# Kernel tuning notes

Hardware: AMD Instinct MI355X
Metric: run time of the kernel (lower is better)

Reference implementation:

```python
"""Interleaved hybrid streaming-encoder trunk, DEPTH = 4 layers.

Layer i uses token mixer (i mod 3): 0 = Conformer convolution module,
1 = forgetting attention (FoX), 2 = S5 diagonal complex state-space layer.
Each layer: h <- h + W_out( mixer(W_in RMSNorm(h)) * SiLU(gate) ), where the
single input projection of the layer also emits the SiLU gate path (Mamba-style
widened branch) and there is no separate channel mixer.

Input  x: (BATCH, SEQ, D_MODEL) float32
Output  : (BATCH, SEQ, D_MODEL)
"""
import math
import jax, jax.numpy as jnp
from jax import lax

D_MODEL = 1024
BATCH = 8
SEQ = 2048
DEPTH = 4

N_MIXERS = 3
Q_BLOCK = 128
RMS_EPS = 1e-6
LN_EPS = 1e-5
CONV_WIDTH = D_MODEL
CONV_K = 31
FOX_HEAD_DIM = 64
FOX_HEADS = D_MODEL // FOX_HEAD_DIM
FOX_WIDTH = FOX_HEADS * FOX_HEAD_DIM
SSM_WIDTH = D_MODEL
SSM_GROUP = 16
SSM_GROUPS = SSM_WIDTH // SSM_GROUP
SSM_STATE = 64
DT_MIN = 1e-3
DT_MAX = 1e-1

N_CONV_LAYERS = len(range(0, DEPTH, N_MIXERS))
N_FOX_LAYERS = len(range(1, DEPTH, N_MIXERS))
N_SSM_LAYERS = len(range(2, DEPTH, N_MIXERS))


def rms_norm(x, g):
    xf = x.astype(jnp.float32)
    y = xf * lax.rsqrt(jnp.mean(xf * xf, axis=-1, keepdims=True) + RMS_EPS)
    return (y * g.astype(jnp.float32)).astype(x.dtype)


def head_rms(x, g):
    xf = x.astype(jnp.float32)
    return xf * lax.rsqrt(jnp.mean(xf * xf, axis=-1, keepdims=True) + RMS_EPS) * g.astype(jnp.float32)


def conv_mixer(h, w_in, conv_w, conv_b, ln_g, ln_b, w_out):
    z = h @ w_in
    a, b, gate = jnp.split(z, 3, axis=-1)
    u = a * jax.nn.sigmoid(b)
    u = lax.conv_general_dilated(
        u, conv_w[:, None, :], window_strides=(1,), padding=[(CONV_K - 1, 0)],
        dimension_numbers=("NWC", "WIO", "NWC"), feature_group_count=CONV_WIDTH,
    ) + conv_b
    uf = u.astype(jnp.float32)
    mu = jnp.mean(uf, axis=-1, keepdims=True)
    var = jnp.mean(jnp.square(uf - mu), axis=-1, keepdims=True)
    uf = (uf - mu) * lax.rsqrt(var + LN_EPS) * ln_g.astype(jnp.float32) + ln_b.astype(jnp.float32)
    u = jax.nn.silu(uf).astype(h.dtype) * jax.nn.silu(gate)
    return u @ w_out


def fox_mixer(h, w_in, f_bias, q_g, k_g, w_out):
    bsz, seq, _ = h.shape
    z = h @ w_in
    q, k, v, gate, f_logit = jnp.split(
        z, [FOX_WIDTH, 2 * FOX_WIDTH, 3 * FOX_WIDTH, 4 * FOX_WIDTH], axis=-1)
    shp = (bsz, seq, FOX_HEADS, FOX_HEAD_DIM)
    q = head_rms(q.reshape(shp), q_g)
    k = head_rms(k.reshape(shp), k_g)
    v = v.reshape(shp).astype(jnp.float32)
    log_f = jax.nn.log_sigmoid(f_logit.astype(jnp.float32) + f_bias.astype(jnp.float32))
    cum = jnp.cumsum(log_f, axis=1).transpose(0, 2, 1)
    scale = 1.0 / math.sqrt(FOX_HEAD_DIM)
    outs = []
    for blk in range(seq // Q_BLOCK):
        q0 = blk * Q_BLOCK
        q1 = q0 + Q_BLOCK
        s = jnp.einsum("bqhd,bkhd->bhqk", q[:, q0:q1], k[:, :q1]) * scale
        decay = cum[:, :, q0:q1, None] - cum[:, :, None, :q1]
        causal = jnp.arange(q0, q1)[:, None] >= jnp.arange(q1)[None, :]
        s = jnp.where(causal, s + decay, -jnp.inf)
        p = jax.nn.softmax(s, axis=-1)
        outs.append(jnp.einsum("bhqk,bkhd->bqhd", p, v[:, :q1]))
    o = jnp.concatenate(outs, axis=1).reshape(bsz, seq, FOX_WIDTH).astype(h.dtype)
    o = o * jax.nn.silu(gate)
    return o @ w_out


def _complex_affine_combine(e1, e2):
    a1r, a1i, b1r, b1i = e1
    a2r, a2i, b2r, b2i = e2
    ar = a2r * a1r - a2i * a1i
    ai = a2r * a1i + a2i * a1r
    br = a2r * b1r - a2i * b1i + b2r
    bi = a2r * b1i + a2i * b1r + b2i
    return (ar, ai, br, bi)


def ssm_mixer(h, w_in, log_dt, a_re, a_im, b_re, b_im, c_re, c_im, d_skip, w_glu, b_glu, w_out):
    bsz, seq, _ = h.shape
    f32 = jnp.float32
    z = h @ w_in
    u, gate = jnp.split(z, 2, axis=-1)
    uf = u.astype(f32)
    a_re = a_re.astype(f32)
    a_im = a_im.astype(f32)
    dt = jnp.exp(log_dt.astype(f32))[:, None]
    mag = jnp.exp(a_re * dt)
    ang = a_im * dt
    abar_re = mag * jnp.cos(ang)
    abar_im = mag * jnp.sin(ang)
    den = a_re * a_re + a_im * a_im
    nr = abar_re - 1.0
    ni = abar_im
    zr = ((nr * a_re + ni * a_im) / den)[..., None]
    zi = ((ni * a_re - nr * a_im) / den)[..., None]
    b_re = b_re.astype(f32)
    b_im = b_im.astype(f32)
    bb_re = zr * b_re - zi * b_im
    bb_im = zr * b_im + zi * b_re
    ug = uf.reshape(bsz, seq, SSM_GROUPS, SSM_GROUP)
    bu_re = jnp.einsum("bsgc,gpc->sbgp", ug, bb_re)
    bu_im = jnp.einsum("bsgc,gpc->sbgp", ug, bb_im)
    ar_t = jnp.broadcast_to(abar_re, (seq, 1, SSM_GROUPS, SSM_STATE))
    ai_t = jnp.broadcast_to(abar_im, (seq, 1, SSM_GROUPS, SSM_STATE))
    _, _, xr, xi = lax.associative_scan(
        _complex_affine_combine, (ar_t, ai_t, bu_re, bu_im), axis=0)
    y = (jnp.einsum("sbgp,gcp->bsgc", xr, c_re.astype(f32))
         - jnp.einsum("sbgp,gcp->bsgc", xi, c_im.astype(f32)))
    y = y.reshape(bsz, seq, SSM_WIDTH) + d_skip.astype(f32) * uf
    g = jax.nn.gelu(y)
    y = g * jax.nn.sigmoid(g @ w_glu.astype(f32) + b_glu.astype(f32))
    y = y.astype(h.dtype) * jax.nn.silu(gate)
    return y @ w_out


def setup_inputs(seed: int = 0) -> dict:
    key = jax.random.key(seed)
    ks = jax.random.split(key, 32)
    nrm = jax.random.normal
    D = D_MODEL
    x = nrm(ks[0], (BATCH, SEQ, D), jnp.float32)
    norm_g = 1.0 + 0.02 * nrm(ks[1], (DEPTH, D), jnp.float32)
    a_w_in = nrm(ks[2], (N_CONV_LAYERS, D, 3 * CONV_WIDTH), jnp.float32) * D ** -0.5
    a_conv_w = nrm(ks[3], (N_CONV_LAYERS, CONV_K, CONV_WIDTH), jnp.float32) * CONV_K ** -0.5
    a_conv_b = 0.02 * nrm(ks[4], (N_CONV_LAYERS, CONV_WIDTH), jnp.float32)
    a_ln_g = 1.0 + 0.02 * nrm(ks[5], (N_CONV_LAYERS, CONV_WIDTH), jnp.float32)
    a_ln_b = 0.02 * nrm(ks[6], (N_CONV_LAYERS, CONV_WIDTH), jnp.float32)
    a_w_out = nrm(ks[7], (N_CONV_LAYERS, CONV_WIDTH, D), jnp.float32) * CONV_WIDTH ** -0.5
    b_w_in = nrm(ks[8], (N_FOX_LAYERS, D, 4 * FOX_WIDTH + FOX_HEADS), jnp.float32) * D ** -0.5
    b_f_bias = jax.random.uniform(ks[9], (N_FOX_LAYERS, FOX_HEADS), jnp.float32, 1.0, 5.0)
    b_q_norm = 1.0 + 0.02 * nrm(ks[10], (N_FOX_LAYERS, FOX_HEAD_DIM), jnp.float32)
    b_k_norm = 1.0 + 0.02 * nrm(ks[11], (N_FOX_LAYERS, FOX_HEAD_DIM), jnp.float32)
    b_w_out = nrm(ks[12], (N_FOX_LAYERS, FOX_WIDTH, D), jnp.float32) * FOX_WIDTH ** -0.5
    G, P, Cg = SSM_GROUPS, SSM_STATE, SSM_GROUP
    c_w_in = nrm(ks[13], (N_SSM_LAYERS, D, 2 * SSM_WIDTH), jnp.float32) * D ** -0.5
    c_log_dt = jax.random.uniform(ks[14], (N_SSM_LAYERS, G), jnp.float32,
                                  math.log(DT_MIN), math.log(DT_MAX))
    c_a_re = -0.5 + 0.01 * nrm(ks[15], (N_SSM_LAYERS, G, P), jnp.float32)
    c_a_im = (jnp.pi * jnp.arange(P, dtype=jnp.float32))[None, None, :] \
        + 0.01 * nrm(ks[16], (N_SSM_LAYERS, G, P), jnp.float32)
    c_b_re = nrm(ks[17], (N_SSM_LAYERS, G, P, Cg), jnp.float32) * (2 * Cg) ** -0.5
    c_b_im = nrm(ks[18], (N_SSM_LAYERS, G, P, Cg), jnp.float32) * (2 * Cg) ** -0.5
    c_c_re = nrm(ks[19], (N_SSM_LAYERS, G, Cg, P), jnp.float32) * 0.5
    c_c_im = nrm(ks[20], (N_SSM_LAYERS, G, Cg, P), jnp.float32) * 0.5
    c_d = nrm(ks[21], (N_SSM_LAYERS, SSM_WIDTH), jnp.float32)
    c_w_glu = nrm(ks[22], (N_SSM_LAYERS, SSM_WIDTH, SSM_WIDTH), jnp.float32) * SSM_WIDTH ** -0.5
    c_b_glu = 0.02 * nrm(ks[23], (N_SSM_LAYERS, SSM_WIDTH), jnp.float32)
    c_w_out = nrm(ks[24], (N_SSM_LAYERS, SSM_WIDTH, D), jnp.float32) * SSM_WIDTH ** -0.5
    return {
        "x": x, "norm_g": norm_g,
        "a_w_in": a_w_in, "a_conv_w": a_conv_w, "a_conv_b": a_conv_b,
        "a_ln_g": a_ln_g, "a_ln_b": a_ln_b, "a_w_out": a_w_out,
        "b_w_in": b_w_in, "b_f_bias": b_f_bias, "b_q_norm": b_q_norm,
        "b_k_norm": b_k_norm, "b_w_out": b_w_out,
        "c_w_in": c_w_in, "c_log_dt": c_log_dt, "c_a_re": c_a_re, "c_a_im": c_a_im,
        "c_b_re": c_b_re, "c_b_im": c_b_im, "c_c_re": c_c_re, "c_c_im": c_c_im,
        "c_d": c_d, "c_w_glu": c_w_glu, "c_b_glu": c_b_glu, "c_w_out": c_w_out,
    }


def reference(x, norm_g,
              a_w_in, a_conv_w, a_conv_b, a_ln_g, a_ln_b, a_w_out,
              b_w_in, b_f_bias, b_q_norm, b_k_norm, b_w_out,
              c_w_in, c_log_dt, c_a_re, c_a_im, c_b_re, c_b_im, c_c_re, c_c_im,
              c_d, c_w_glu, c_b_glu, c_w_out):
    h = x
    for layer in range(DEPTH):
        kind = layer % N_MIXERS
        j = layer // N_MIXERS
        hn = rms_norm(h, norm_g[layer])
        if kind == 0:
            y = conv_mixer(hn, a_w_in[j], a_conv_w[j], a_conv_b[j], a_ln_g[j], a_ln_b[j], a_w_out[j])
        elif kind == 1:
            y = fox_mixer(hn, b_w_in[j], b_f_bias[j], b_q_norm[j], b_k_norm[j], b_w_out[j])
        else:
            y = ssm_mixer(hn, c_w_in[j], c_log_dt[j], c_a_re[j], c_a_im[j], c_b_re[j], c_b_im[j],
                          c_c_re[j], c_c_im[j], c_d[j], c_w_glu[j], c_b_glu[j], c_w_out[j])
        h = h + y
    return h
```

## Files before the change

### kernel.hip

```cpp
#include <hip/hip_runtime.h>
#include <hip/hip_cooperative_groups.h>
#include <cstdio>
#include <cstdint>
#include <cmath>
namespace cg = cooperative_groups;

constexpr int BATCH = 8, SEQ = 2048, DMODEL = 1024, MTOK = BATCH * SEQ;
constexpr int CONV_K = 31, NHEADS = 16, HDIM = 64, NGRP = 64, NST = 64, CGRP = 16;
constexpr float RMS_EPS = 1e-6f, LN_EPS = 1e-5f, LOG2E = 1.4426950408889634f;

namespace pg8 {
#define PG8_LAS __attribute__((address_space(3)))
typedef unsigned short bf16_t;
typedef short bf16x8 __attribute__((ext_vector_type(8)));
typedef float f32x4 __attribute__((ext_vector_type(4)));
typedef unsigned u32x4 __attribute__((ext_vector_type(4)));
constexpr int BM = 256, BK = 64, HALF = 128, HTB = HALF * BK * 2  , STAGE_BYTES = 8 * HTB, NXCD = 8, WGM = 8;

__host__ __device__ __forceinline__ int lds_byte(int r, int c) { const int st = (r >> 4) * 2 + (c >> 5), rr = r & 15, cc = c & 31, ob = rr * 64 + cc * 2; return st * 1024 + (ob ^ (((ob >> 9) & 1) << 5)); }
__host__ __device__ __forceinline__ void stage_rc(int b, int& R, int& C) { const int st = b / 1024, sb = b % 1024, swz = sb ^ (((sb >> 9) & 1) << 5); R = (st >> 1) * 16 + swz / 64; C = (st & 1) * 32 + (swz % 64) / 2; }
__host__ __device__ __forceinline__ int perm32(int rho) { const int n = rho >> 4, i = rho & 15; return 8 * (i >> 2) + 4 * n + (i & 3); }

struct Unit { int pm, pn; };
struct Gemm { const bf16_t* A; const bf16_t* Bt; int M, N, K; };

struct StaticOrder {
    int nM, nN, nwg, G, c;
    __host__ __device__ void init(int M, int N, int G_, int c_) { nM = M / BM; nN = N / BM; nwg = nM * nN; G = G_; c = c_; }
    __host__ __device__ bool next(int i, Unit& u) const {
        const long L = (long)i * G + c; if (L >= nwg) return false;
        int wgid = (int)L; { const int q = nwg / NXCD, r = nwg % NXCD, xcd = wgid % NXCD, off = wgid / NXCD; wgid = (xcd < r ? xcd * (q + 1) : r * (q + 1) + (xcd - r) * q) + off; }
        const int nig = WGM * nN, gid = wgid / nig, fm = gid * WGM, gsz = (nM - fm) < WGM ? (nM - fm) : WGM;
        u.pm = fm + ((wgid % nig) % gsz); u.pn = (wgid % nig) / gsz; return true;
    }
    __device__ __forceinline__ void a_ready(const Unit&) const {}
    __device__ __forceinline__ void done(const Unit&) const {}
};
__device__ __forceinline__ unsigned cvt_pk_bf16(float lo, float hi) { unsigned r; asm volatile("v_cvt_pk_bf16_f32 %0, %1, %2" : "=v"(r) : "v"(lo), "v"(hi)); return r; }
typedef float f32x2 __attribute__((ext_vector_type(2)));
typedef unsigned u32x2 __attribute__((ext_vector_type(2)));
__device__ __forceinline__ float sigm(float x) { return __builtin_amdgcn_rcpf(1.0f + __builtin_amdgcn_exp2f(-1.4426950408889634f * x)); }
__device__ __forceinline__ float silu(float x) { return x * sigm(x); }
__device__ __forceinline__ float bflo(unsigned w) { return __uint_as_float(w << 16); }
__device__ __forceinline__ float bfhi(unsigned w) { return __uint_as_float(w & 0xffff0000u); }
__device__ __forceinline__ void row_scales(float (&sc)[2][4], const float* P, int row0, int fq) {
#pragma unroll
    for (int ai = 0; ai < 2; ++ai)
#pragma unroll
        for (int m = 0; m < 4; ++m) { const f32x4 p = *(const f32x4*)(P + (size_t)(row0 + ai * HALF + m * 16) * 16 + 4 * fq);
            float s = (p[0] + p[1]) + (p[2] + p[3]); s += __shfl_xor(s, 16); s += __shfl_xor(s, 32);
            sc[ai][m] = rsqrtf(s * (1.0f / 1024.0f) + 1e-6f); }
}
struct EpiConvIn {
    static constexpr bool PERM = true, AFTER_DRAIN = false;
    const float* P; bf16_t* U; bf16_t* SG;
    __device__ __forceinline__ void operator()(const f32x4 (&acc)[2][2][4][2], const Unit& u, int wr, int wc, int fr, int fq) const {
        const int row0 = u.pm * BM + wr * 64 + fr; float sc[2][4]; row_scales(sc, P, row0, fq);
        if (u.pn < 8) {
            bf16_t* base = U + u.pn * 128 + wc * 32 + 8 * fq;
#pragma unroll
            for (int ai = 0; ai < 2; ++ai)
#pragma unroll
                for (int m = 0; m < 4; ++m) { const float s = sc[ai][m];
                    const f32x4 a0 = acc[ai][0][m][0] * s, a1 = acc[ai][0][m][1] * s, b0 = acc[ai][1][m][0] * s, b1 = acc[ai][1][m][1] * s; u32x4 w;
                    w.x = cvt_pk_bf16(a0[0] * sigm(b0[0]), a0[1] * sigm(b0[1])); w.y = cvt_pk_bf16(a0[2] * sigm(b0[2]), a0[3] * sigm(b0[3]));
                    w.z = cvt_pk_bf16(a1[0] * sigm(b1[0]), a1[1] * sigm(b1[1])); w.w = cvt_pk_bf16(a1[2] * sigm(b1[2]), a1[3] * sigm(b1[3]));
                    *(u32x4*)(base + (size_t)(row0 + ai * HALF + m * 16) * 1024) = w; }
        } else {
            bf16_t* base = SG + (u.pn - 8) * 256 + wc * 32 + 8 * fq;
#pragma unroll
            for (int ai = 0; ai < 2; ++ai)
#pragma unroll
                for (int m = 0; m < 4; ++m) { const float s = sc[ai][m];
#pragma unroll
                    for (int bj = 0; bj < 2; ++bj) { const f32x4 v0 = acc[ai][bj][m][0] * s, v1 = acc[ai][bj][m][1] * s; u32x4 w;
                        w.x = cvt_pk_bf16(silu(v0[0]), silu(v0[1])); w.y = cvt_pk_bf16(silu(v0[2]), silu(v0[3])); w.z = cvt_pk_bf16(silu(v1[0]), silu(v1[1])); w.w = cvt_pk_bf16(silu(v1[2]), silu(v1[3]));
                        *(u32x4*)(base + (size_t)(row0 + ai * HALF + m * 16) * 1024 + bj * HALF) = w; } }
        }
    }
};
struct EpiFoxIn {
    static constexpr bool PERM = true, AFTER_DRAIN = false;
    const float* P; bf16_t* Q; bf16_t* K; bf16_t* V; bf16_t* SG; const float* qg; const float* kg;
    __device__ __forceinline__ void operator()(const f32x4 (&acc)[2][2][4][2], const Unit& u, int wr, int wc, int fr, int fq) const {
        const int row0 = u.pm * BM + wr * 64 + fr; float sc[2][4]; row_scales(sc, P, row0, fq);
        const int sec = u.pn >> 2, colb = (4 * (u.pn & 3) + wc) * 64 + 8 * fq;
        if (sec < 2) {
            const float* g = sec == 0 ? qg : kg; bf16_t* dst = (sec == 0 ? Q : K) + colb; const float post = sec == 0 ? 0.125f * 1.4426950408889634f : 1.0f;
            f32x4 gv[2][2];
#pragma unroll
            for (int bj = 0; bj < 2; ++bj)
#pragma unroll
                for (int n = 0; n < 2; ++n) gv[bj][n] = *(const f32x4*)(g + 32 * bj + 8 * fq + 4 * n);
#pragma unroll
            for (int ai = 0; ai < 2; ++ai)
#pragma unroll
                for (int m = 0; m < 4; ++m) { const float s = sc[ai][m]; f32x4 x[2][2]; float ss = 0.f;
#pragma unroll
                    for (int bj = 0; bj < 2; ++bj)
#pragma unroll
                        for (int n = 0; n < 2; ++n) { x[bj][n] = acc[ai][bj][m][n] * s; ss += (x[bj][n][0] * x[bj][n][0] + x[bj][n][1] * x[bj][n][1]) + (x[bj][n][2] * x[bj][n][2] + x[bj][n][3] * x[bj][n][3]); }
                    ss += __shfl_xor(ss, 16); ss += __shfl_xor(ss, 32);
                    const float r = rsqrtf(ss * (1.0f / 64.0f) + 1e-6f) * post;
#pragma unroll
                    for (int bj = 0; bj < 2; ++bj) { const f32x4 y0 = x[bj][0] * gv[bj][0] * r, y1 = x[bj][1] * gv[bj][1] * r; u32x4 w;
                        w.x = cvt_pk_bf16(y0[0], y0[1]); w.y = cvt_pk_bf16(y0[2], y0[3]); w.z = cvt_pk_bf16(y1[0], y1[1]); w.w = cvt_pk_bf16(y1[2], y1[3]);
                        *(u32x4*)(dst + (size_t)(row0 + ai * HALF + m * 16) * 1024 + 32 * bj) = w; } }
        } else {
            bf16_t* dst = (sec == 2 ? V : SG) + colb;
#pragma unroll
            for (int ai = 0; ai < 2; ++ai)
#pragma unroll
                for (int m = 0; m < 4; ++m) { const float s = sc[ai][m];
#pragma unroll
                    for (int bj = 0; bj < 2; ++bj) { f32x4 v0 = acc[ai][bj][m][0] * s, v1 = acc[ai][bj][m][1] * s;
                        if (sec == 3) { v0 = (f32x4){silu(v0[0]), silu(v0[1]), silu(v0[2]), silu(v0[3])}; v1 = (f32x4){silu(v1[0]), silu(v1[1]), silu(v1[2]), silu(v1[3])}; }
                        u32x4 w; w.x = cvt_pk_bf16(v0[0], v0[1]); w.y = cvt_pk_bf16(v0[2], v0[3]); w.z = cvt_pk_bf16(v1[0], v1[1]); w.w = cvt_pk_bf16(v1[2], v1[3]);
                        *(u32x4*)(dst + (size_t)(row0 + ai * HALF + m * 16) * 1024 + 32 * bj) = w; } }
        }
    }
};
struct EpiSsmIn {
    static constexpr bool PERM = true, AFTER_DRAIN = false;
    const float* P; bf16_t* U; bf16_t* SG;
    __device__ __forceinline__ void operator()(const f32x4 (&acc)[2][2][4][2], const Unit& u, int wr, int wc, int fr, int fq) const {
        const int row0 = u.pm * BM + wr * 64 + fr; float sc[2][4]; row_scales(sc, P, row0, fq);
        const bool gate = u.pn >= 4; bf16_t* dst = (gate ? SG : U) + (u.pn & 3) * 256 + wc * 32 + 8 * fq;
#pragma unroll
        for (int ai = 0; ai < 2; ++ai)
#pragma unroll
            for (int m = 0; m < 4; ++m) { const float s = sc[ai][m];
#pragma unroll
                for (int bj = 0; bj < 2; ++bj) { f32x4 v0 = acc[ai][bj][m][0] * s, v1 = acc[ai][bj][m][1] * s;
                    if (gate) { v0 = (f32x4){silu(v0[0]), silu(v0[1]), silu(v0[2]), silu(v0[3])}; v1 = (f32x4){silu(v1[0]), silu(v1[1]), silu(v1[2]), silu(v1[3])}; }
                    u32x4 w; w.x = cvt_pk_bf16(v0[0], v0[1]); w.y = cvt_pk_bf16(v0[2], v0[3]); w.z = cvt_pk_bf16(v1[0], v1[1]); w.w = cvt_pk_bf16(v1[2], v1[3]);
                    *(u32x4*)(dst + (size_t)(row0 + ai * HALF + m * 16) * 1024 + bj * HALF) = w; } }
    }
};
struct EpiOut {
    static constexpr bool PERM = true, AFTER_DRAIN = false;
    bf16_t* hb; float* P; float* out; int last;
    __device__ __forceinline__ void operator()(const f32x4 (&acc)[2][2][4][2], const Unit& u, int wr, int wc, int fr, int fq) const {
        const int row0 = u.pm * BM + wr * 64 + fr, col0 = u.pn * BM + wc * 32 + 8 * fq;
#pragma unroll
        for (int ai = 0; ai < 2; ++ai)
#pragma unroll
            for (int m = 0; m < 4; ++m) { const int row = row0 + ai * HALF + m * 16; float ss = 0.f;
#pragma unroll
                for (int bj = 0; bj < 2; ++bj) { const size_t off = (size_t)row * 1024 + col0 + bj * HALF;
                    const u32x4 r = *(const u32x4*)(hb + off);
                    const f32x4 h0 = (f32x4){bflo(r.x), bfhi(r.x), bflo(r.y), bfhi(r.y)} + acc[ai][bj][m][0], h1 = (f32x4){bflo(r.z), bfhi(r.z), bflo(r.w), bfhi(r.w)} + acc[ai][bj][m][1];
                    if (last) { __builtin_nontemporal_store(h0, (f32x4*)(out + off)); __builtin_nontemporal_store(h1, (f32x4*)(out + off + 4)); }
                    else { ss += ((h0[0] * h0[0] + h0[1] * h0[1]) + (h0[2] * h0[2] + h0[3] * h0[3])) + ((h1[0] * h1[0] + h1[1] * h1[1]) + (h1[2] * h1[2] + h1[3] * h1[3]));
                        u32x4 w; w.x = cvt_pk_bf16(h0[0], h0[1]); w.y = cvt_pk_bf16(h0[2], h0[3]); w.z = cvt_pk_bf16(h1[0], h1[1]); w.w = cvt_pk_bf16(h1[2], h1[3]); *(u32x4*)(hb + off) = w; } }
                if (!last) { ss += __shfl_xor(ss, 16); ss += __shfl_xor(ss, 32); if (fq == 0) P[(size_t)row * 16 + 4 * u.pn + wc] = ss; } }
    }
};
struct EpiGlu {
    static constexpr bool PERM = true, AFTER_DRAIN = false;
    const bf16_t* G; const bf16_t* SG; const float* bias; bf16_t* Y;
    __device__ __forceinline__ void operator()(const f32x4 (&acc)[2][2][4][2], const Unit& u, int wr, int wc, int fr, int fq) const {
        const int row0 = u.pm * BM + wr * 64 + fr, col0 = u.pn * BM + wc * 32 + 8 * fq;
        f32x4 bv[2][2];
#pragma unroll
        for (int bj = 0; bj < 2; ++bj)
#pragma unroll
            for (int n = 0; n < 2; ++n) bv[bj][n] = *(const f32x4*)(bias + col0 + bj * HALF + 4 * n);
#pragma unroll
        for (int ai = 0; ai < 2; ++ai)
#pragma unroll
            for (int m = 0; m < 4; ++m)
#pragma unroll
                for (int bj = 0; bj < 2; ++bj) { const size_t off = (size_t)(row0 + ai * HALF + m * 16) * 1024 + col0 + bj * HALF;
                    const u32x4 gq = *(const u32x4*)(G + off), sq = *(const u32x4*)(SG + off);
                    const f32x4 t0 = acc[ai][bj][m][0] + bv[bj][0], t1 = acc[ai][bj][m][1] + bv[bj][1]; u32x4 w;
                    w.x = cvt_pk_bf16(bflo(gq.x) * sigm(t0[0]) * bflo(sq.x), bfhi(gq.x) * sigm(t0[1]) * bfhi(sq.x));
                    w.y = cvt_pk_bf16(bflo(gq.y) * sigm(t0[2]) * bflo(sq.y), bfhi(gq.y) * sigm(t0[3]) * bfhi(sq.y));
                    w.z = cvt_pk_bf16(bflo(gq.z) * sigm(t1[0]) * bflo(sq.z), bfhi(gq.z) * sigm(t1[1]) * bfhi(sq.z));
                    w.w = cvt_pk_bf16(bflo(gq.w) * sigm(t1[2]) * bflo(sq.w), bfhi(gq.w) * sigm(t1[3]) * bfhi(sq.w));
                    *(u32x4*)(Y + off) = w; }
    }
};

template <class Epi, class Sched, bool ALIGN_EPI = false, bool SP2 = false>
__device__ __forceinline__ void gemm_phase(PG8_LAS unsigned char* lds, const Gemm g, const Sched& S, const Epi& E, const int tid) {
    const int wid = __builtin_amdgcn_readfirstlane(tid >> 6), lane = tid & 63, wr = wid >> 2, wc = wid & 3, fr = lane & 15, fq = lane >> 4;
    const int K = g.K, nt = K / BK;
    unsigned voffA[2], voffB[2];
#pragma unroll
    for (int i = 0; i < 2; ++i) { int R, C; stage_rc(tid * 16 + i * 8192, R, C); const int Rb = Epi::PERM ? ((R & ~31) + perm32(R & 31)) : R;
        voffA[i] = (unsigned)(R * K + C) * 2u; voffB[i] = (unsigned)(Rb * K + C) * 2u; }
    const size_t kstep = (size_t)(BK * 2);
    const size_t hstep = (size_t)HALF * K * 2;
    const size_t tstep = 2 * hstep;
    const unsigned ldsw = (unsigned)wid * 1024u;
    const int aoff = lds_byte(wr * 64 + fr, fq * 8), boff = lds_byte(wc * 32 + fr, fq * 8);
#define PG8_SA(b, h) (((b) * 2 + (h)) * HTB)
#define PG8_SB(b, h) ((4 + (b) * 2 + (h)) * HTB)
#define PG8_STAGE(bufoff, gbase, voff) do { _Pragma("unroll") for (int _i = 0; _i < 2; ++_i) \
        __builtin_amdgcn_global_load_lds((const unsigned*)((const char*)(gbase) + (voff)[_i]), (PG8_LAS unsigned*)(lds + (bufoff) + ldsw + _i * 8192), 16, 0, 0); } while (0)
#define PG8_LDA(dst, b, h) do { _Pragma("unroll") for (int m = 0; m < 4; ++m) _Pragma("unroll") for (int k = 0; k < 2; ++k) dst[m][k] = *(const PG8_LAS bf16x8*)(lds + PG8_SA(b, h) + aoff + m * 2048 + k * 1024); } while (0)
#define PG8_LDB(dst, b, h) do { _Pragma("unroll") for (int n = 0; n < 2; ++n) _Pragma("unroll") for (int k = 0; k < 2; ++k) dst[n][k] = *(const PG8_LAS bf16x8*)(lds + PG8_SB(b, h) + boff + n * 2048 + k * 1024); } while (0)
#define PG8_MMA(ai, bj, At, Bt) do { __builtin_amdgcn_s_setprio(1); _Pragma("unroll") for (int m = 0; m < 4; ++m) _Pragma("unroll") for (int n = 0; n < 2; ++n) _Pragma("unroll") for (int k = 0; k < 2; ++k) \
        acc[ai][bj][m][n] = __builtin_amdgcn_mfma_f32_16x16x32_bf16(Bt[n][k], At[m][k], acc[ai][bj][m][n], 0, 0, 0); __builtin_amdgcn_s_setprio(0); } while (0)
#define PG8_WAIT_V(n) asm volatile("s_waitcnt vmcnt(" #n ")" ::: "memory")
#define PG8_WAIT_L(n) asm volatile("s_waitcnt lgkmcnt(" #n ")" ::: "memory")
#define PG8_BAR __builtin_amdgcn_s_barrier()
#define PG8_SCHED __builtin_amdgcn_sched_barrier(0)
    Unit cur, nxt; int ui = 0;
    if (!S.next(0, cur)) return;
    f32x4 acc[2][2][4][2];
#pragma unroll
    for (int a = 0; a < 2; ++a)
#pragma unroll
        for (int b = 0; b < 2; ++b)
#pragma unroll
            for (int m = 0; m < 4; ++m)
#pragma unroll
                for (int n = 0; n < 2; ++n) acc[a][b][m][n] = (f32x4){0.f, 0.f, 0.f, 0.f};
    bf16x8 At[4][2], B0[2][2], B1[2][2];
    const char* cA = (const char*)g.A + (size_t)cur.pm * tstep; const char* cB = (const char*)g.Bt + (size_t)cur.pn * tstep;
    S.a_ready(cur);
    if constexpr (SP2) {
        PG8_STAGE(PG8_SB(0, 0), cB, voffB); PG8_STAGE(PG8_SB(0, 1), cB + hstep, voffB); PG8_STAGE(PG8_SA(0, 0), cA, voffA); PG8_STAGE(PG8_SA(0, 1), cA + hstep, voffA);
        if (wr == 1) PG8_BAR;
        PG8_WAIT_V(2); PG8_BAR;
        PG8_STAGE(PG8_SB(1, 0), cB + kstep, voffB); PG8_STAGE(PG8_SA(1, 0), cA + kstep, voffA); PG8_STAGE(PG8_SB(1, 1), cB + hstep + kstep, voffB);
        PG8_WAIT_V(6); PG8_BAR;
    } else {
        PG8_STAGE(PG8_SB(0, 0), cB, voffB); PG8_STAGE(PG8_SA(0, 0), cA, voffA); PG8_STAGE(PG8_SB(0, 1), cB + hstep, voffB); PG8_STAGE(PG8_SA(0, 1), cA + hstep, voffA);
        if (wr == 1) PG8_BAR;
        PG8_WAIT_V(4); PG8_BAR;
        PG8_STAGE(PG8_SB(1, 0), cB + kstep, voffB); PG8_STAGE(PG8_SA(1, 0), cA + kstep, voffA); PG8_STAGE(PG8_SB(1, 1), cB + hstep + kstep, voffB);
        PG8_WAIT_V(6); PG8_BAR;
    }
    for (;;) {
        const bool has_next = S.next(ui + 1, nxt);
        const char* nA = has_next ? (const char*)g.A + (size_t)nxt.pm * tstep : cA; const char* nB = has_next ? (const char*)g.Bt + (size_t)nxt.pn * tstep : cB;
        for (int t = 0; t < nt; t += 2) {
            const bool last = (t == nt - 2);
            const char* a1 = cA + (size_t)(t + 1) * kstep;
            const char* a2 = last ? nA : cA + (size_t)(t + 2) * kstep; const char* b2 = last ? nB : cB + (size_t)(t + 2) * kstep;
            const char* a3 = a2 + kstep; const char* b3 = b2 + kstep;
            if (last && has_next) S.a_ready(nxt);
            if constexpr (SP2) {
            PG8_LDB(B0, 0, 0); PG8_LDB(B1, 0, 1); PG8_SCHED; PG8_LDA(At, 0, 0); PG8_STAGE(PG8_SA(1, 1), a1 + hstep, voffA);
            PG8_WAIT_V(8); PG8_WAIT_L(0); PG8_BAR; PG8_MMA(0, 0, At, B0); PG8_MMA(0, 1, At, B1); PG8_BAR; PG8_SCHED;
            PG8_LDA(At, 0, 1); PG8_STAGE(PG8_SB(0, 0), b2, voffB); PG8_STAGE(PG8_SB(0, 1), b2 + hstep, voffB); PG8_STAGE(PG8_SA(0, 0), a2, voffA);
            PG8_WAIT_V(8); PG8_WAIT_L(0); PG8_BAR; PG8_MMA(1, 0, At, B0); PG8_MMA(1, 1, At, B1); PG8_BAR; PG8_SCHED;
            PG8_LDB(B0, 1, 0); PG8_LDB(B1, 1, 1); PG8_SCHED; PG8_LDA(At, 1, 0); PG8_STAGE(PG8_SA(0, 1), a2 + hstep, voffA);
            PG8_WAIT_V(8); PG8_WAIT_L(0); PG8_BAR; PG8_MMA(0, 0, At, B0); PG8_MMA(0, 1, At, B1); PG8_BAR; PG8_SCHED;
            PG8_LDA(At, 1, 1); PG8_STAGE(PG8_SB(1, 0), b3, voffB); PG8_STAGE(PG8_SB(1, 1), b3 + hstep, voffB); PG8_STAGE(PG8_SA(1, 0), a3, voffA);
            PG8_WAIT_V(8); PG8_WAIT_L(0); PG8_BAR; PG8_MMA(1, 0, At, B0); PG8_MMA(1, 1, At, B1); PG8_BAR; PG8_SCHED;
            } else {
            PG8_LDB(B0, 0, 0); PG8_SCHED; PG8_LDA(At, 0, 0); PG8_STAGE(PG8_SA(1, 1), a1 + hstep, voffA);
            PG8_WAIT_L(8); PG8_BAR; PG8_WAIT_L(0); PG8_MMA(0, 0, At, B0); PG8_BAR; PG8_SCHED;
            PG8_LDB(B1, 0, 1); PG8_STAGE(PG8_SB(0, 0), b2, voffB);
            PG8_BAR; PG8_WAIT_L(0); PG8_MMA(0, 1, At, B1); PG8_BAR;
            PG8_LDA(At, 0, 1); PG8_STAGE(PG8_SA(0, 0), a2, voffA);
            PG8_BAR; PG8_WAIT_L(0); PG8_MMA(1, 0, At, B0); PG8_BAR; PG8_SCHED;
            PG8_STAGE(PG8_SB(0, 1), b2 + hstep, voffB);
            PG8_WAIT_V(6); PG8_BAR; PG8_MMA(1, 1, At, B1); PG8_BAR;
            PG8_LDB(B0, 1, 0); PG8_SCHED; PG8_LDA(At, 1, 0); PG8_STAGE(PG8_SA(0, 1), a2 + hstep, voffA);
            PG8_WAIT_L(8); PG8_BAR; PG8_WAIT_L(0); PG8_MMA(0, 0, At, B0); PG8_BAR; PG8_SCHED;
            PG8_LDB(B1, 1, 1); PG8_STAGE(PG8_SB(1, 0), b3, voffB);
            PG8_BAR; PG8_WAIT_L(0); PG8_MMA(0, 1, At, B1); PG8_BAR;
            PG8_LDA(At, 1, 1); PG8_STAGE(PG8_SA(1, 0), a3, voffA);
            PG8_BAR; PG8_WAIT_L(0); PG8_MMA(1, 0, At, B0); PG8_BAR; PG8_SCHED;
            PG8_STAGE(PG8_SB(1, 1), b3 + hstep, voffB);
            PG8_WAIT_V(6); PG8_BAR; PG8_MMA(1, 1, At, B1); PG8_BAR;
            }
        }
        if constexpr (ALIGN_EPI) { if (wr == 0) PG8_BAR; }
        if constexpr (!Epi::AFTER_DRAIN) { E(acc, cur, wr, wc, fr, fq); S.done(cur); }
        if (!has_next) break;
#pragma unroll
        for (int a = 0; a < 2; ++a)
#pragma unroll
            for (int b = 0; b < 2; ++b)
#pragma unroll
                for (int m = 0; m < 4; ++m)
#pragma unroll
                    for (int n = 0; n < 2; ++n) acc[a][b][m][n] = (f32x4){0.f, 0.f, 0.f, 0.f};
        cur = nxt; cA = nA; cB = nB; ++ui;
        if constexpr (ALIGN_EPI) { if (wr == 1) PG8_BAR; }
    }
    PG8_WAIT_V(0);
    if constexpr (!ALIGN_EPI) { if (wr == 0) PG8_BAR; }
    PG8_BAR;
    if constexpr (Epi::AFTER_DRAIN) { E.fused(acc, cur, wr, wc, fr, fq, lds, wid, lane); S.done(cur); }
#undef PG8_SA
#undef PG8_SB
#undef PG8_STAGE
#undef PG8_LDA
#undef PG8_LDB
#undef PG8_MMA
#undef PG8_WAIT_V
#undef PG8_WAIT_L
#undef PG8_BAR
#undef PG8_SCHED
}
}
#include <hip/hip_bf16.h>
#include <cmath>
namespace attn_body {
using bf16=__hip_bfloat16;
using bf16x8=__attribute__((ext_vector_type(8)))short;
using s16x4=__attribute__((ext_vector_type(4)))short;
using f32x16=__attribute__((ext_vector_type(16)))float;
using u32x4=__attribute__((ext_vector_type(4)))unsigned;
constexpr int BATCH=8,NHEAD=16,SEQ=2048,D=64,DM=NHEAD*D;
constexpr int NW=8,QBLK=32,QB=QBLK*NW,KVBLK=64,NQB=SEQ/QB;
constexpr int ATTN_PITCH=DM, ATTN_UNIT_ROWS=QB;
__device__ __forceinline__ int crow(int r,int hi){return (r&3)+8*(r>>2)+4*hi;}
#define SBAR() __builtin_amdgcn_sched_barrier(0)
__device__ __forceinline__ void cmask(f32x16&p0,f32x16&p1,int jb,int qrel,int hi){
  const float NEG=-INFINITY; int kb=64*jb+4*hi;
  #pragma unroll
  for(int r=0;r<16;++r){int kv=kb+(r&3)+8*(r>>2); if(kv>qrel)p0[r]=NEG; if(kv+32>qrel)p1[r]=NEG;}
}

constexpr int NSLOT=3, SLOTB=8192;
constexpr int LDS_K=0, LDS_V=NSLOT*SLOTB, LDS_WS=2*NSLOT*SLOTB, LDS_OST=LDS_WS+NW*64*4, LDS_CK=LDS_OST+NW*4096, LDS_BYTES=LDS_CK+SEQ*8;
constexpr float C2=0.125f*1.4426950408889634f;
__device__ __forceinline__ void glds16(const void*gsrc,unsigned lds_dst){unsigned keep;
  asm volatile("s_mov_b32 %0, m0\n\ts_mov_b32 m0, %2\n\ts_nop 0\n\tglobal_load_lds_dwordx4 %1, off\n\ts_mov_b32 m0, %0":"=&s"(keep):"v"(gsrc),"s"(lds_dst):"memory");}
__device__ __forceinline__ float max3f(float a,float b,float c){float r;asm("v_max3_f32 %0, %1, %2, %3":"=v"(r):"v"(a),"v"(b),"v"(c));return r;}
__device__ __forceinline__ float max2f(float a,float b){float r;asm("v_max_f32_e32 %0, %1, %2":"=v"(r):"v"(a),"v"(b));return r;}
__device__ __forceinline__ float fadd_s(float a,float b){float r;asm("v_add_f32_e32 %0, %1, %2":"=v"(r):"v"(a),"v"(b));return r;}
__device__ __forceinline__ float fsub_s(float a,float b){float r;asm("v_sub_f32_e32 %0, %1, %2":"=v"(r):"v"(a),"v"(b));return r;}
typedef float f32x2_t __attribute__((ext_vector_type(2))); typedef __bf16 bf16x2_t __attribute__((ext_vector_type(2)));
__device__ __forceinline__ unsigned cvtpk_s(float lo,float hi){f32x2_t v={lo,hi};bf16x2_t b=__builtin_convertvector(v,bf16x2_t);return __builtin_bit_cast(unsigned,b);}
#define WAIT_BAR(N) asm volatile("s_waitcnt vmcnt(" #N ") lgkmcnt(0)\n\ts_barrier":::"memory")

__device__ __forceinline__ void qkt(f32x16&p0,f32x16&p1,const char*Kslot,const bf16x8*qr,int r32,int hi){
  const char*kb=Kslot+hi*1024+r32*16;
  #pragma unroll
  for(int d0=0;d0<4;++d0){
    const bf16x8 b0=*reinterpret_cast<const bf16x8*>(kb+d0*2048);
    const bf16x8 b1=*reinterpret_cast<const bf16x8*>(kb+d0*2048+512);
    p0=__builtin_amdgcn_mfma_f32_32x32x16_bf16(b0,qr[d0],p0,0,0,0);p1=__builtin_amdgcn_mfma_f32_32x32x16_bf16(b1,qr[d0],p1,0,0,0);}
}
typedef __attribute__((address_space(3))) const char* lds_cptr;
typedef short v4i16_t __attribute__((ext_vector_type(4)));
__device__ __forceinline__ void kload8(bf16x8*kf,lds_cptr kp){
  kf[0]=*(const __attribute__((address_space(3))) bf16x8*)(kp);      kf[1]=*(const __attribute__((address_space(3))) bf16x8*)(kp+512);
  kf[2]=*(const __attribute__((address_space(3))) bf16x8*)(kp+2048); kf[3]=*(const __attribute__((address_space(3))) bf16x8*)(kp+2560);
  kf[4]=*(const __attribute__((address_space(3))) bf16x8*)(kp+4096); kf[5]=*(const __attribute__((address_space(3))) bf16x8*)(kp+4608);
  kf[6]=*(const __attribute__((address_space(3))) bf16x8*)(kp+6144); kf[7]=*(const __attribute__((address_space(3))) bf16x8*)(kp+6656);
}
__device__ __forceinline__ void kload2(bf16x8*kf,lds_cptr kp,int j){ kf[2*j]=*(const __attribute__((address_space(3))) bf16x8*)(kp+j*2048); kf[2*j+1]=*(const __attribute__((address_space(3))) bf16x8*)(kp+j*2048+512); }
__device__ __forceinline__ s16x4 vtr(lds_cptr p){ return __builtin_bit_cast(s16x4,__builtin_amdgcn_ds_read_tr16_b64_v4i16((__attribute__((address_space(3))) v4i16_t*)p)); }
__device__ __forceinline__ float rowmax(const f32x16&p0,const f32x16&p1){
  float a=max3f(p0[0],p0[1],p1[0]),b=max3f(p0[2],p0[3],p1[1]);a=max3f(a,p1[2],p1[3]);
  #pragma unroll
  for(int r=4;r<16;r+=4){a=max3f(a,p0[r],p0[r+1]);b=max3f(b,p0[r+2],p0[r+3]);a=max3f(a,p1[r],p1[r+1]);b=max3f(b,p1[r+2],p1[r+3]);}
  const float m=max2f(a,b);
  auto rr=__builtin_amdgcn_permlane32_swap(__float_as_uint(m),__float_as_uint(m),false,false);
  return max2f(__uint_as_float(rr[0]),__uint_as_float(rr[1]));
}
__device__ __forceinline__ void pv(f32x16*o,int vb,bf16x8 pa0,bf16x8 pa1,bf16x8 pa2,bf16x8 pa3){
  #pragma unroll
  for(int d0=0;d0<2;++d0){s16x4 lo[4],hi[4];
    #pragma unroll
    for(int ks=0;ks<4;++ks){
      asm volatile("ds_read_b64_tr_b16 %0,%1 offset:%c2":"=&v"(lo[ks]):"v"(vb),"i"(d0*4096+ks*1024):"memory");
      asm volatile("ds_read_b64_tr_b16 %0,%1 offset:%c2":"=&v"(hi[ks]):"v"(vb),"i"(d0*4096+ks*1024+512):"memory");}
    asm volatile("s_waitcnt lgkmcnt(0)":::"memory");SBAR();
    #define PK(k) (bf16x8){lo[k][0],lo[k][1],lo[k][2],lo[k][3],hi[k][0],hi[k][1],hi[k][2],hi[k][3]}
    o[d0]=__builtin_amdgcn_mfma_f32_32x32x16_bf16(pa0,PK(0),o[d0],0,0,0);
    o[d0]=__builtin_amdgcn_mfma_f32_32x32x16_bf16(pa1,PK(1),o[d0],0,0,0);
    o[d0]=__builtin_amdgcn_mfma_f32_32x32x16_bf16(pa2,PK(2),o[d0],0,0,0);
    o[d0]=__builtin_amdgcn_mfma_f32_32x32x16_bf16(pa3,PK(3),o[d0],0,0,0);
    #undef PK
  }
}

typedef __attribute__((address_space(3))) const float* lds_fptr;
typedef float f32x4_t __attribute__((ext_vector_type(4)));
typedef unsigned u32x2_t __attribute__((ext_vector_type(2)));
__device__ __forceinline__ unsigned bfr(float f){ const unsigned u=__float_as_uint(f); return (u+0x7fffu+((u>>16)&1u))>>16; }
__device__ __forceinline__ void split3(float v,unsigned&h,unsigned&m,unsigned&l){ h=bfr(v); const float r=v-__uint_as_float(h<<16); m=bfr(r); const float r2=r-__uint_as_float(m<<16); l=bfr(r2); }
__device__ __forceinline__ bf16x8 kxfrag(lds_cptr p){ const u32x2_t w=*(const __attribute__((address_space(3))) u32x2_t*)p; const u32x4 f={w[0],w[1],0xBF80BF80u,0u}; return __builtin_bit_cast(bf16x8,f); }
__device__ __forceinline__ bf16x8 mkqx(float mh,int hi){ unsigned h,m,l; split3(mh,h,m,l); u32x4 f={0x3F803F80u,0x3F80u|(h<<16),m|(l<<16),0u}; if(hi)f=u32x4{0u,0u,0u,0u}; return __builtin_bit_cast(bf16x8,f); }
#ifndef ATTN_STORE16
#define ATTN_STORE16(p,v) (*(u32x4*)(p)=(v))
#endif
template<int THRL> __device__ __forceinline__ void attn_unit(int b,int h,int qb,const bf16*Q,const bf16*__restrict__ K,const bf16*__restrict__ V,const bf16*__restrict__ SG,bf16*O,char*shm,const int tid_in,const bool pre,const bool nxt,const float bref){
  int tid=tid_in; asm volatile("":"+v"(tid));
  const int lane=tid&63,r32=lane&31,hi=lane>>5; const int wid=__builtin_amdgcn_readfirstlane(tid>>6);
  const long rowbase=(long)b*SEQ; const int q0=qb*QB;
  const bf16*Qw=Q+(rowbase+q0+wid*QBLK)*DM+h*D;
  const bf16*Kh=K+rowbase*DM+h*D,*Vh=V+rowbase*DM+h*D;
  const unsigned lds0=(unsigned)(uintptr_t)shm;
  float*wsf=(float*)(shm+LDS_WS)+wid*64;
  const bf16*ksrc=Kh+(long)lane*DM+wid*8;
  const bf16*vsrc=Vh+(long)(16*(wid&3)+(lane>>2))*DM+(wid>>2)*32+(lane&3)*8;
  const unsigned kdst=lds0+LDS_K+wid*1024, vdst=lds0+LDS_V+wid*1024;
  #define DMA_K(t,slot) glds16(ksrc+(long)(t)*KVBLK*DM,(unsigned)__builtin_amdgcn_readfirstlane(kdst+(slot)))
  #define DMA_V(t,slot) glds16(vsrc+(long)(t)*KVBLK*DM,(unsigned)__builtin_amdgcn_readfirstlane(vdst+(slot)))
  const int vb0=(int)(lds0+LDS_V)+((lane>>4)&1)*32+(lane&3)*8+(4*hi+((lane&15)>>2))*64;
  const char*Kbase=shm+LDS_K; bf16x8 kf[8];
  const lds_cptr shm3=(lds_cptr)shm; const lds_cptr kxp=shm3+LDS_CK+r32*8; const lds_cptr kp0=shm3+LDS_K+hi*1024+r32*16; const lds_cptr vp0=shm3+LDS_V+((lane>>4)&1)*32+(lane&3)*8+(4*hi+((lane&15)>>2))*64;
  const int NT=(q0+QB)/KVBLK;
  if(!pre){DMA_K(0,0);DMA_V(0,0);DMA_K(1,SLOTB);}
  bf16x8 qr[4];
  #pragma unroll
  for(int d0=0;d0<4;++d0)qr[d0]=*reinterpret_cast<const bf16x8*>(&Qw[(long)r32*DM+d0*16+hi*8]);
  float l_reg=0.f;f32x16 o[2];o[0]=f32x16{};o[1]=f32x16{};
  const int qrel=wid*QBLK+r32;
  #define CMASK(P0,P1,t) do{int jb_=(t)-(NT-4); if(jb_>=0)cmask(P0,P1,jb_,qrel,hi);}while(0)
  f32x16 pA0,pA1,pB0,pB1;
  int sl_prev=0,sl_cur=0,sl_next=SLOTB;
  #define ROT() do{sl_prev=sl_cur;sl_cur=sl_next;sl_next=(sl_next==(NSLOT-1)*SLOTB)?0:sl_next+SLOTB;}while(0)
  if(!pre){DMA_K(2,2*SLOTB);}
  WAIT_BAR(3);
  float mref; { const u32x2_t w=*(const __attribute__((address_space(3))) u32x2_t*)(shm3+LDS_CK+(q0+wid*QBLK+r32)*8); mref=(__uint_as_float(w[0]<<16)+__uint_as_float(w[0]&0xffff0000u))+__uint_as_float(w[1]<<16)+bref; }
  const bf16x8 qx=mkqx(mref,hi); const f32x16 zero16=f32x16{};
  pA0=__builtin_amdgcn_mfma_f32_32x32x16_bf16(kxfrag(kxp),qx,zero16,0,0,0); pA1=__builtin_amdgcn_mfma_f32_32x32x16_bf16(kxfrag(kxp+256),qx,zero16,0,0,0);
  qkt(pA0,pA1,Kbase,qr,r32,hi);asm volatile("s_nop 15\n\ts_nop 7":"+v"(pA0),"+v"(pA1));CMASK(pA0,pA1,0);
  _Pragma("unroll") for(int r=0;r<16;++r){pA0[r]=__builtin_amdgcn_exp2f(pA0[r]);pA1[r]=__builtin_amdgcn_exp2f(pA1[r]);}
  WAIT_BAR(0);
  DMA_K(3,0);DMA_V(1,SLOTB);
  ROT();
  kload8(kf,kp0+sl_cur);
  WAIT_BAR(2);
  s16x4 vlo[8],vhi[8]; u32x4 pw0,pw1,pw2,pw3;
  #define PKW(P,B) cvtpk_s(P[B],P[B+1])
  #define PAF(k) __builtin_bit_cast(bf16x8,pw##k)
  #define VFR(i) (bf16x8){vlo[i][0],vlo[i][1],vlo[i][2],vlo[i][3],vhi[i][0],vhi[i][1],vhi[i][2],vhi[i][3]}
  #define PIN(x) asm volatile("":"+v"(x))
  #define MX3(a,b,c) __builtin_fmaxf(__builtin_fmaxf((a),(b)),(c))
  #define GAPA(MF,A0,A1,A2,A3,W0,W1,PW) do{ MF; sacc+=A0; sacc+=A1; sacc+=A2; sacc+=A3; PIN(sacc); W0; W1; PIN(PW); SBAR(); }while(0)
  #define EX(v) __builtin_amdgcn_exp2f(v)
  #define GAPB(MF,X,B) do{ MF; X[B]=EX(X[B]); X[B+1]=EX(X[B+1]); X[B+2]=EX(X[B+2]); X[B+3]=EX(X[B+3]); PIN(X); SBAR(); }while(0)
  #define VRD(i) do{ vlo[i]=vtr(vp_+(((i)>>2)*4096+((i)&3)*1024)); vhi[i]=vtr(vp_+(((i)>>2)*4096+((i)&3)*1024+512)); }while(0)
  #define KRD(G,j) do{ if(G){ kload2(kf,kp0+sl_next,j); SBAR(); } }while(0)
  #define STEP(C0,C1,P0,P1,t,GK,GV,GL) do{ SBAR(); \
    const lds_cptr vp_=vp0+sl_prev; \
    C0=__builtin_amdgcn_mfma_f32_32x32x16_bf16(kxfrag(kxp+(t)*512),qx,zero16,0,0,0); C1=__builtin_amdgcn_mfma_f32_32x32x16_bf16(kxfrag(kxp+(t)*512+256),qx,zero16,0,0,0); SBAR(); \
    VRD(0); SBAR(); float sacc=(P0[0]+P0[1]); \
    GAPA(C0=__builtin_amdgcn_mfma_f32_32x32x16_bf16(kf[0],qr[0],C0,0,0,0), P0[2],P0[3],P0[4],P0[5],     pw0[0]=PKW(P0,0), pw0[1]=PKW(P0,2), pw0); \
    VRD(4); SBAR(); GAPA(C1=__builtin_amdgcn_mfma_f32_32x32x16_bf16(kf[1],qr[0],C1,0,0,0), P0[6],P0[7],P0[8],P0[9],     pw0[2]=PKW(P0,4), pw0[3]=PKW(P0,6), pw0); \
    VRD(1); SBAR(); GAPA(C0=__builtin_amdgcn_mfma_f32_32x32x16_bf16(kf[2],qr[1],C0,0,0,0),   P0[10],P0[11],P0[12],P0[13], pw1[0]=PKW(P0,8), pw1[1]=PKW(P0,10), pw1); \
    VRD(5); SBAR(); GAPA(C1=__builtin_amdgcn_mfma_f32_32x32x16_bf16(kf[3],qr[1],C1,0,0,0),   P0[14],P0[15],P1[0],P1[1],   pw1[2]=PKW(P0,12),pw1[3]=PKW(P0,14), pw1); \
    VRD(2); SBAR(); GAPA(C0=__builtin_amdgcn_mfma_f32_32x32x16_bf16(kf[4],qr[2],C0,0,0,0),   P1[2],P1[3],P1[4],P1[5],     pw2[0]=PKW(P1,0), pw2[1]=PKW(P1,2), pw2); \
    VRD(6); SBAR(); GAPA(C1=__builtin_amdgcn_mfma_f32_32x32x16_bf16(kf[5],qr[2],C1,0,0,0),   P1[6],P1[7],P1[8],P1[9],     pw2[2]=PKW(P1,4), pw2[3]=PKW(P1,6), pw2); \
    VRD(3); SBAR(); GAPA(C0=__builtin_amdgcn_mfma_f32_32x32x16_bf16(kf[6],qr[3],C0,0,0,0),   P1[10],P1[11],P1[12],P1[13], pw3[0]=PKW(P1,8), pw3[1]=PKW(P1,10), pw3); \
    VRD(7); SBAR(); GAPA(C1=__builtin_amdgcn_mfma_f32_32x32x16_bf16(kf[7],qr[3],C1,0,0,0),   P1[14],P1[15],0.f,0.f,       pw3[2]=PKW(P1,12),pw3[3]=PKW(P1,14), pw3); \
    l_reg+=sacc; \
    if(GK){DMA_K((t)+3,sl_cur);} if(GV){DMA_V((t)+1,sl_next);} \
    CMASK(C0,C1,t); \
    SBAR(); \
    GAPB(o[0]=__builtin_amdgcn_mfma_f32_32x32x16_bf16(PAF(0),VFR(0),o[0],0,0,0), C0,0); \
    GAPB(o[1]=__builtin_amdgcn_mfma_f32_32x32x16_bf16(PAF(0),VFR(4),o[1],0,0,0), C0,4); \
    KRD(GL,0); GAPB(o[0]=__builtin_amdgcn_mfma_f32_32x32x16_bf16(PAF(1),VFR(1),o[0],0,0,0), C0,8); \
    KRD(GL,1); GAPB(o[1]=__builtin_amdgcn_mfma_f32_32x32x16_bf16(PAF(1),VFR(5),o[1],0,0,0), C0,12); \
    KRD(GL,2); GAPB(o[0]=__builtin_amdgcn_mfma_f32_32x32x16_bf16(PAF(2),VFR(2),o[0],0,0,0), C1,0); \
    KRD(GL,3); GAPB(o[1]=__builtin_amdgcn_mfma_f32_32x32x16_bf16(PAF(2),VFR(6),o[1],0,0,0), C1,4); \
    GAPB(o[0]=__builtin_amdgcn_mfma_f32_32x32x16_bf16(PAF(3),VFR(3),o[0],0,0,0), C1,8); \
    GAPB(o[1]=__builtin_amdgcn_mfma_f32_32x32x16_bf16(PAF(3),VFR(7),o[1],0,0,0), C1,12); \
    }while(0)
  int t=1;
  #undef CMASK
  #define CMASK(P0,P1,t) do{}while(0)
  for(;t+5<NT;t+=2){
    STEP(pB0,pB1,pA0,pA1,t,true,true,true);     WAIT_BAR(2); ROT();
    STEP(pA0,pA1,pB0,pB1,t+1,true,true,true);   WAIT_BAR(2); ROT();
  }
  #undef CMASK
  #define CMASK(P0,P1,t) do{int jb_=(t)-(NT-4); if(jb_>=0)cmask(P0,P1,jb_,qrel,hi);}while(0)
  #define ENDW(tt) do{ if((tt)+3<NT){WAIT_BAR(2);} else if((tt)+2<NT){WAIT_BAR(1);} else {WAIT_BAR(0);} }while(0)
  for(;t+1<NT;t+=2){
    STEP(pB0,pB1,pA0,pA1,t,(t+3<NT),(t+1<NT),(t+1<NT));       ENDW(t);   ROT();
    STEP(pA0,pA1,pB0,pB1,t+1,(t+4<NT),(t+2<NT),(t+2<NT));     ENDW(t+1); ROT();
  }
  STEP(pB0,pB1,pA0,pA1,NT-1,false,false,false);
  u32x4 sgv[4]; { const bf16*SGw=SG+(rowbase+q0+wid*QBLK)*DM+h*D;
    #pragma unroll
    for(int i=0;i<4;++i) sgv[i]=*(const u32x4*)(SGw+(long)(i*8+(lane>>3))*DM+(lane&7)*8); }
  SBAR();
  { float sacc=pB0[0]+pB0[1]; _Pragma("unroll") for(int r=2;r<16;++r)sacc+=pB0[r]; _Pragma("unroll") for(int r=0;r<16;++r)sacc+=pB1[r]; l_reg+=sacc;
    pw0=(u32x4){PKW(pB0,0),PKW(pB0,2),PKW(pB0,4),PKW(pB0,6)};pw1=(u32x4){PKW(pB0,8),PKW(pB0,10),PKW(pB0,12),PKW(pB0,14)};pw2=(u32x4){PKW(pB1,0),PKW(pB1,2),PKW(pB1,4),PKW(pB1,6)};pw3=(u32x4){PKW(pB1,8),PKW(pB1,10),PKW(pB1,12),PKW(pB1,14)};
    SBAR(); pv(o,vb0+sl_cur,PAF(0),PAF(1),PAF(2),PAF(3)); }
  asm volatile("s_waitcnt lgkmcnt(0)\n\ts_barrier":::"memory");
  if(nxt){DMA_K(0,0);DMA_V(0,0);DMA_K(1,SLOTB);DMA_K(2,2*SLOTB);}
  #undef PKW
  #undef PAF
  #undef VFR
  #undef PIN
  #undef MX3
  #undef GAPA
  #undef GAPB
  #undef EX
  #undef VRD
  #undef KRD
  #undef STEP
  #undef ENDW
  {auto rr=__builtin_amdgcn_permlane32_swap(__float_as_uint(l_reg),__float_as_uint(l_reg),false,false);l_reg=__uint_as_float(rr[0])+__uint_as_float(rr[1]);}
  if(hi==0)wsf[32+r32]=l_reg;asm volatile("s_waitcnt lgkmcnt(0)":::"memory");
  float rli[16];
  #pragma unroll
  for(int r=0;r<16;++r)rli[r]=__builtin_amdgcn_rcpf(wsf[32+crow(r,hi)]);
  bf16*Ow=O+(rowbase+q0+wid*QBLK)*DM+h*D;
  { bf16*stg=(bf16*)(shm+LDS_OST)+wid*2048;
    #pragma unroll
    for(int r=0;r<16;++r){const int orow=crow(r,hi);
      #pragma unroll
      for(int d0=0;d0<2;++d0)stg[orow*64+d0*32+r32]=__float2bfloat16(o[d0][r]*rli[r]);}
    asm volatile("s_waitcnt lgkmcnt(0)":::"memory");
    #pragma unroll
    for(int i=0;i<4;++i){const int row=i*8+(lane>>3),ch=lane&7; u32x4 v=*(const u32x4*)(stg+row*64+ch*8); const u32x4 g=sgv[i];
      #pragma unroll
      for(int e=0;e<4;++e){ const float lo=__uint_as_float(v[e]<<16)*__uint_as_float(g[e]<<16), hh=__uint_as_float(v[e]&0xffff0000u)*__uint_as_float(g[e]&0xffff0000u); v[e]=cvtpk_s(lo,hh); }
      ATTN_STORE16(Ow+(long)row*DM+ch*8,v);} }
  asm volatile("s_waitcnt lgkmcnt(0)":::"memory");
  #undef DMA_K
  #undef DMA_V
  #undef CMASK
  #undef ROT
}
constexpr int ATTN_LDS_BYTES=LDS_BYTES;
struct AttnTensors { const bf16* Q; const bf16* K; const bf16* V; const bf16* SG; bf16* O; const float* cumloc; const float* ctot; const float* qg; const float* kg; };
struct AttnUnit { int bh; int qb; };
struct StaticOrder {
  int vcu, G, nb;
  __device__ __forceinline__ explicit StaticOrder(int grid,int block,int nbatch):vcu((grid%8==0)?(block%8)*(grid/8)+block/8:block),G(grid),nb(nbatch){}
  __device__ __forceinline__ bool next(int i,AttnUnit&u)const{
    if(G==2*nb*NHEAD){ if(i>=4)return false; const int s=vcu&1; u.bh=vcu>>1; u.qb=(i==0)?s:(i==1)?7-s:(i==2)?3-s:4+s; return true; }
    const int id=vcu+i*G; if(id>=nb*NHEAD*NQB)return false; u.bh=id/NQB; u.qb=id%NQB; return true; }
  __device__ __forceinline__ void a_ready(const AttnUnit&)const{}
  __device__ __forceinline__ void done(const AttnUnit&)const{}
};
template<class Sched,int THRL=8> __device__ __forceinline__ void attn_phase(char*lds,const AttnTensors&T,const Sched&S,const int tid){
  AttnUnit u,un; int cur_bh=-1; bool pre=false; bool has=S.next(0,u);
  float bref; { float gq=fabsf(T.qg[tid&63]),gk=fabsf(T.kg[tid&63]);
    #pragma unroll
    for(int o=1;o<64;o<<=1){ gq=fmaxf(gq,__shfl_xor(gq,o)); gk=fmaxf(gk,__shfl_xor(gk,o)); }
    bref=8.0f*1.4426950408889634f*gq*gk+1.0f; }
  for(int i=0;has;++i){ S.a_ready(u); const bool hasn=S.next(i+1,un); const bool nxt=hasn&&un.bh==u.bh;
    if(u.bh!=cur_bh){ cur_bh=u.bh;
      int tq=tid; asm volatile("":"+v"(tq));
      const int b_=u.bh/NHEAD,h_=u.bh%NHEAD,l_=tq&31,c_=tq>>4;
      float v=T.ctot[(size_t)(b_*(SEQ/64)+l_)*16+h_];
      #pragma unroll
      for(int o=1;o<32;o<<=1){ const float nn=__shfl_up(v,o,32); if(l_>=o)v+=nn; }
      const float pre=__shfl(v,(c_+31)&31,32); const float base=(c_==0)?0.f:pre;
      const f32x4_t cl=*(const f32x4_t*)(T.cumloc+((size_t)u.bh)*SEQ+4*tq);
      { u32x4 w0,w1; unsigned h_,m_,l_;
        split3(-(cl[0]+base),h_,m_,l_); w0[0]=h_|(m_<<16); w0[1]=l_|0xBF800000u; split3(-(cl[1]+base),h_,m_,l_); w0[2]=h_|(m_<<16); w0[3]=l_|0xBF800000u;
        split3(-(cl[2]+base),h_,m_,l_); w1[0]=h_|(m_<<16); w1[1]=l_|0xBF800000u; split3(-(cl[3]+base),h_,m_,l_); w1[2]=h_|(m_<<16); w1[3]=l_|0xBF800000u;
        *(u32x4*)(lds+LDS_CK+32*tq)=w0; *(u32x4*)(lds+LDS_CK+32*tq+16)=w1; }
      asm volatile("s_waitcnt vmcnt(0) lgkmcnt(0)\n\ts_barrier":::"memory"); }
    attn_unit<THRL>(u.bh/NHEAD,u.bh%NHEAD,u.qb,T.Q,T.K,T.V,T.SG,T.O,lds,tid,pre,nxt,bref); S.done(u); pre=nxt; u=un; has=hasn; }
}
#undef SBAR
#undef WAIT_BAR
}
#define LAS __attribute__((address_space(3)))
typedef unsigned short bf16_t;
typedef short bf16x8_t __attribute__((ext_vector_type(8)));
typedef float f32x4 __attribute__((ext_vector_type(4)));
typedef float f32x2 __attribute__((ext_vector_type(2)));
typedef unsigned u32x4 __attribute__((ext_vector_type(4)));
constexpr int NWAVES = 8;
constexpr int RING_BYTES = 131072, LDS_BYTES = 147456, MISC_OFF = LDS_BYTES - 256;
static_assert(attn_body::LDS_BYTES <= RING_BYTES, "attention scratch must fit the ring region");
constexpr size_t MiB = 1u << 20;
constexpr size_t WS_P = 1 * MiB, WS_CUMLOC = 2 * MiB, WS_CTOT = 3 * MiB, WS_SSM = 4 * MiB, WS_W = 16 * MiB, WS_HB = 52 * MiB;
constexpr size_t WS_B1 = 84 * MiB, WS_B2 = 116 * MiB, WS_B3 = 148 * MiB, WS_B4 = 180 * MiB, WS_Y = 212 * MiB, WS_END = 244 * MiB;
constexpr int W_C0IN = 0, W_C0OUT = 3072, W_FIN = 4096, W_FF = 8192, W_FOUT = 8448, W_SIN = 9472, W_SGLU = 11520, W_SOUT = 12544, W_C1IN = 13568, W_C1OUT = 16640, W_ROWS = 17664;
static_assert(WS_W + (size_t)W_ROWS * 2048 <= WS_HB, "weights fit");

__device__ __forceinline__ unsigned f2bf_(float f) { unsigned u = __builtin_bit_cast(unsigned, f); return (u + 0x7fffu + ((u >> 16) & 1u)) >> 16; }
__device__ __forceinline__ unsigned pk2(float lo, float hi) { return f2bf_(lo) | (f2bf_(hi) << 16); }
__device__ __forceinline__ float wave_sum(float v) {
#pragma unroll
    for (int o = 1; o < 64; o <<= 1) v += __shfl_xor(v, o);
    return v;
}
#define GAS __attribute__((address_space(1)))
#define RLX_AGENT __ATOMIC_RELAXED, __HIP_MEMORY_SCOPE_AGENT
#define LDS_WAIT() asm volatile("s_waitcnt lgkmcnt(0)" ::: "memory")
#define VM_WAIT() asm volatile("s_waitcnt vmcnt(0)" ::: "memory")
#define XB_TMO      128
#define XB_XCNT(j)  (256  + 64 * (j))
#define XB_XSUB(j)  (1280 + 64 * (j))
#define XB_XGEN(j)  (2304 + 64 * (j))
#define XB_TOP      3328
#define XB_TOPGEN   3392
#define XCD_BAR_WORDS 3456
#define XB_SPIN_CAP (1u << 18)

__device__ __forceinline__ unsigned xb_ld(unsigned* p)              { return __hip_atomic_load(p, __ATOMIC_RELAXED, __HIP_MEMORY_SCOPE_AGENT); }
__device__ __forceinline__ unsigned xb_add(unsigned* p, unsigned v) { return __hip_atomic_fetch_add(p, v, __ATOMIC_RELAXED, __HIP_MEMORY_SCOPE_AGENT); }
__device__ __forceinline__ unsigned xb_xcc_id() { return (unsigned)__builtin_amdgcn_s_getreg((3 << 11) | 20) & 0xFu; }
#define XB_SPIN(cond, bar) do { unsigned _sp = 0; while (cond) { __builtin_amdgcn_s_sleep(1); \
    if ((++_sp & 255u) == 0u) { if (xb_ld(&(bar)[XB_TMO])) break; if (_sp > XB_SPIN_CAP) { atomicAdd(&(bar)[XB_TMO], 1u); break; } } } } while (0)

struct XcdBarrier {
    unsigned* bar; unsigned x; unsigned gsz;
    volatile LAS unsigned* st;
};

__device__ __forceinline__ XcdBarrier xcd_barrier_post(unsigned* bar, volatile LAS unsigned* st, const int tid, unsigned gsz) {
    XcdBarrier b; b.bar = bar; b.x = xb_xcc_id(); b.st = st; b.gsz = gsz;
    if (tid == 0) (void)xb_add(&bar[XB_XCNT(b.x)], 1u);
    return b;
}
__device__ __forceinline__ void xcd_barrier_complete(unsigned* bar, unsigned x, unsigned& nloc, unsigned& nx, const unsigned G) {
    unsigned sum, cnt, mine, sp = 0u;
    for (;;) {
        sum = 0u; cnt = 0u; mine = 0u;
#pragma unroll
        for (unsigned j = 0; j < 16; ++j) { const unsigned c = xb_ld(&bar[XB_XCNT(j)]); sum += c; cnt += (c > 0u) ? 1u : 0u; mine = (j == x) ? c : mine; }
        if (sum == G) break;
        __builtin_amdgcn_s_sleep(1);
        if ((++sp & 255u) == 0u) { if (xb_ld(&bar[XB_TMO])) break; if (sp > XB_SPIN_CAP) { atomicAdd(&bar[XB_TMO], 1u); break; } }
    }
    nloc = mine > 0u ? mine : 1u; nx = cnt > 0u ? cnt : 1u;
}

__device__ __forceinline__ void xcd_barrier(const XcdBarrier& b, const int tid) {
    asm volatile("s_waitcnt vmcnt(0)" ::: "memory");
    __syncthreads();
    if (tid == 0) {
        unsigned* bar = b.bar;
        __builtin_amdgcn_s_waitcnt(0);
        unsigned nloc = b.st[0], nx = b.st[1];
        if (nloc == 0u) { xcd_barrier_complete(bar, b.x, nloc, nx, b.gsz); b.st[0] = nloc; b.st[1] = nx; }
        const unsigned old = xb_add(&bar[XB_XSUB(b.x)], 1u);
        const unsigned gen = old / nloc;
        if (old + 1u == (gen + 1u) * nloc) {
            __builtin_amdgcn_fence(__ATOMIC_RELEASE, "agent");
            asm volatile("s_waitcnt vmcnt(0)" ::: "memory");
            const unsigned og = xb_add(&bar[XB_TOP], 1u);
            const unsigned tg = og / nx;
            if (og + 1u == (tg + 1u) * nx) xb_add(&bar[XB_TOPGEN], 1u);
            else XB_SPIN(xb_ld(&bar[XB_TOPGEN]) == tg, bar);
            __builtin_amdgcn_fence(__ATOMIC_ACQUIRE, "agent");
            xb_add(&bar[XB_XGEN(b.x)], 1u);
            asm volatile("s_waitcnt vmcnt(0)" ::: "memory");
        } else {
            XB_SPIN(xb_ld(&bar[XB_XGEN(b.x)]) == gen, bar);
            __builtin_amdgcn_fence(__ATOMIC_ACQUIRE, "agent");
            asm volatile("s_waitcnt vmcnt(0)" ::: "memory");
        }
    }
    __syncthreads();
}

__device__ __forceinline__ int lane_id_fresh() { int r; asm volatile("v_mbcnt_lo_u32_b32 %0, -1, 0\n\tv_mbcnt_hi_u32_b32 %0, -1, %0" : "=v"(r)); return r; }
struct Args { const float* in[25]; float* out; unsigned char* ws; int ph_lo, ph_hi; };

__device__ __forceinline__ int dst_row32(int s, int mode) {
    if (mode == 1) { if (s < 1024) return 256 * (s >> 7) + (s & 127); if (s < 2048) { const int t = s - 1024; return 256 * (t >> 7) + 128 + (t & 127); } return s; }
    if (mode == 2) { const int sec = s >> 10, hd = (s & 1023) >> 6, bj = (s & 63) >> 5, e = s & 31; return 1024 * sec + 256 * (hd >> 2) + 128 * bj + 32 * (hd & 3) + e; }
    return s;
}
__device__ __forceinline__ void p0_transpose_item(const float* W, int ldw, int N, const float* gain, bf16_t* WT, int mode, int item, int lane) {
    const int nblk = N / 64, kb = item / nblk, nb = item % nblk, k0 = 64 * kb, n0 = 64 * nb, q = lane >> 4, nn = lane & 15;
    f32x4 v[16]; f32x4 gk[4];
    const float* src = W + (size_t)(k0 + 16 * q) * ldw + n0 + 4 * nn;
#pragma unroll
    for (int i = 0; i < 16; ++i) v[i] = __builtin_nontemporal_load((const f32x4*)(src + (size_t)i * ldw));
#pragma unroll
    for (int i = 0; i < 4; ++i) gk[i] = (f32x4){1.f, 1.f, 1.f, 1.f};
    if (gain) {
#pragma unroll
        for (int i = 0; i < 4; ++i) gk[i] = *(const f32x4*)(gain + k0 + 16 * q + 4 * i);
    }
#pragma unroll
    for (int i = 0; i < 16; ++i) v[i] = v[i] * gk[i >> 2][i & 3];
#pragma unroll
    for (int e = 0; e < 4; ++e) { const int n = 4 * nn + e, r = dst_row32(n0 + (n & 32), mode) + (n & 31); bf16_t* d = WT + (size_t)r * 1024 + k0 + 16 * q;
#pragma unroll
        for (int h = 0; h < 2; ++h) { u32x4 o; o.x = pk2(v[8 * h][e], v[8 * h + 1][e]); o.y = pk2(v[8 * h + 2][e], v[8 * h + 3][e]); o.z = pk2(v[8 * h + 4][e], v[8 * h + 5][e]); o.w = pk2(v[8 * h + 6][e], v[8 * h + 7][e]);
            *(u32x4*)(d + 8 * h) = o; } }
}
constexpr int P0_I3072 = 16 * 3072 / 64, P0_NITEMS = 2 * (16 * 3072 / 64) + 5 * (16 * 1024 / 64) + 16 * 4096 / 64 + 16 * 2048 / 64;
__device__ __forceinline__ void p0_prologue(const Args& a, LAS unsigned char* lds, int vcu, int G, const int tid, const int item_lo, const int item_hi, const bool do_wf, const int row_lo, const int row_hi) {
    const int lane = tid & 63, wave = __builtin_amdgcn_readfirstlane(tid >> 6);
    const int gw = vcu * NWAVES + wave, NGW = G * NWAVES;
    bf16_t* WB = (bf16_t*)(a.ws + WS_W);
    const float* ng = a.in[1];
    constexpr int I3072 = 16 * 3072 / 64, I1024 = 16 * 1024 / 64, I4096 = 16 * 4096 / 64, I2048 = 16 * 2048 / 64;
    const int NITEMS = item_hi - item_lo;
    const int nfull = NITEMS / NGW, nloop = nfull + ((NITEMS - nfull * NGW) + G * NWAVES - 1) / (G * NWAVES);
    for (int k = 0; k < nloop; ++k) {
        const int it = k < nfull ? k * NGW + gw : nfull * NGW + (k - nfull) * NGW + vcu + G * wave;
        if (it >= NITEMS) continue;
        int r = it + item_lo;
        if (r < I3072) { p0_transpose_item(a.in[2], 3072, 3072, ng, WB + (size_t)W_C0IN * 1024, 1, r, lane); continue; } r -= I3072;
        if (r < I1024) { p0_transpose_item(a.in[7], 1024, 1024, nullptr, WB + (size_t)W_C0OUT * 1024, 0, r, lane); continue; } r -= I1024;
        if (r < I4096) { p0_transpose_item(a.in[8], 4112, 4096, ng + 1024, WB + (size_t)W_FIN * 1024, 2, r, lane); continue; } r -= I4096;
        if (r < I1024) { p0_transpose_item(a.in[12], 1024, 1024, nullptr, WB + (size_t)W_FOUT * 1024, 0, r, lane); continue; } r -= I1024;
        if (r < I2048) { p0_transpose_item(a.in[13], 2048, 2048, ng + 2048, WB + (size_t)W_SIN * 1024, 0, r, lane); continue; } r -= I2048;
        if (r < I1024) { p0_transpose_item(a.in[22], 1024, 1024, nullptr, WB + (size_t)W_SGLU * 1024, 0, r, lane); continue; } r -= I1024;
        if (r < I1024) { p0_transpose_item(a.in[24], 1024, 1024, nullptr, WB + (size_t)W_SOUT * 1024, 0, r, lane); continue; } r -= I1024;
        if (r < I3072) { p0_transpose_item(a.in[2] + (size_t)1024 * 3072, 3072, 3072, ng + 3072, WB + (size_t)W_C1IN * 1024, 1, r, lane); continue; } r -= I3072;
        p0_transpose_item(a.in[7] + (size_t)1024 * 1024, 1024, 1024, nullptr, WB + (size_t)W_C1OUT * 1024, 0, r, lane);
    }
    if (do_wf) for (int e = vcu * 512 + tid; e < 16 * 1024; e += G * 512) { const int n = e >> 10, k = e & 1023; WB[(size_t)(W_FF + n) * 1024 + k] = (bf16_t)f2bf_(a.in[8][(size_t)k * 4112 + 4096 + n] * ng[1024 + k]); }
    bf16_t* hb = (bf16_t*)(a.ws + WS_HB); float* P = (float*)(a.ws + WS_P);
    for (int m0 = row_lo + 4 * gw; m0 < row_hi; m0 += 4 * NGW) {
        f32x4 v[4][4];
#pragma unroll
        for (int r = 0; r < 4; ++r)
#pragma unroll
            for (int j = 0; j < 4; ++j) v[r][j] = __builtin_nontemporal_load(((const f32x4*)(a.in[0] + (size_t)(m0 + r) * 1024)) + lane + 64 * j);
#pragma unroll
        for (int r = 0; r < 4; ++r) { float s = 0.f; unsigned long long* o8 = (unsigned long long*)(hb + (size_t)(m0 + r) * 1024) + lane;
#pragma unroll
            for (int j = 0; j < 4; ++j) { const f32x4 x = v[r][j]; s += (x[0] * x[0] + x[1] * x[1]) + (x[2] * x[2] + x[3] * x[3]);
                o8[64 * j] = (unsigned long long)pk2(x[0], x[1]) | ((unsigned long long)pk2(x[2], x[3]) << 32); }
            s = wave_sum(s);
            if (lane < 4) ((f32x4*)(P + (size_t)(m0 + r) * 16))[lane] = (f32x4){lane == 0 ? s : 0.f, 0.f, 0.f, 0.f}; }
    }
}
__device__ __forceinline__ void conv_phase(LAS unsigned char* lds, const bf16_t* U, const bf16_t* SG, const float* cw, const float* cb, const float* lg, const float* lb, bf16_t* Y, int vcu, int G, const int tid, const int mtok) {
    const int lane = tid & 63, wave = __builtin_amdgcn_readfirstlane(tid >> 6);
    f32x2 w[CONV_K];
#pragma unroll
    for (int j = 0; j < CONV_K; ++j) w[j] = *(const f32x2*)(cw + (size_t)j * 1024 + 2 * tid);
    const f32x2 bias = *(const f32x2*)(cb + 2 * tid);
    LAS float* tile = (LAS float*)lds;
    for (int unit = vcu; unit < mtok / 32; unit += G) {
        const int t0 = unit * 32, seq0 = t0 & ~(SEQ - 1);

        f32x2 out[32];
#pragma unroll
        for (int tt = 0; tt < 32; ++tt) out[tt] = bias;
#pragma unroll
        for (int i = 0; i < 62; ++i) {
            const int row = t0 - 30 + i, rowc = row < seq0 ? seq0 : row;
            const unsigned raw = *(const unsigned*)(U + (size_t)rowc * 1024 + 2 * tid);
            f32x2 uv; uv.x = __uint_as_float(raw << 16); uv.y = __uint_as_float(raw & 0xffff0000u);
            if (row < seq0) uv = (f32x2){0.f, 0.f};
#pragma unroll
            for (int tt = (i > 30 ? i - 30 : 0); tt <= (i < 31 ? i : 31); ++tt) out[tt] += w[i - tt] * uv;
        }
#pragma unroll
        for (int tt = 0; tt < 32; ++tt) *(LAS f32x2*)(tile + tt * 1024 + 2 * tid) = out[tt];
        __syncthreads();
        {
            u32x4 sgv[4][2]; f32x4 gg[4], bbv[4];
#pragma unroll
            for (int q = 0; q < 4; ++q)
#pragma unroll
                for (int hf = 0; hf < 2; ++hf) sgv[q][hf] = __builtin_nontemporal_load((const u32x4*)(SG + (size_t)(t0 + wave * 4 + q) * 1024 + 8 * lane + 512 * hf));
#pragma unroll
            for (int hf = 0; hf < 2; ++hf) { gg[2 * hf] = *(const f32x4*)(lg + 8 * lane + 512 * hf); gg[2 * hf + 1] = *(const f32x4*)(lg + 8 * lane + 512 * hf + 4);
                bbv[2 * hf] = *(const f32x4*)(lb + 8 * lane + 512 * hf); bbv[2 * hf + 1] = *(const f32x4*)(lb + 8 * lane + 512 * hf + 4); }
            f32x4 v[4][4]; float s1[4], s2[4];
#pragma unroll
            for (int q = 0; q < 4; ++q) { const LAS float* tr = tile + (wave * 4 + q) * 1024 + 8 * lane;
                v[q][0] = *(const LAS f32x4*)(tr); v[q][1] = *(const LAS f32x4*)(tr + 4); v[q][2] = *(const LAS f32x4*)(tr + 512); v[q][3] = *(const LAS f32x4*)(tr + 516);
                s1[q] = 0.f; s2[q] = 0.f;
#pragma unroll
                for (int j = 0; j < 4; ++j) { s1[q] += (v[q][j][0] + v[q][j][1]) + (v[q][j][2] + v[q][j][3]); s2[q] += (v[q][j][0] * v[q][j][0] + v[q][j][1] * v[q][j][1]) + (v[q][j][2] * v[q][j][2] + v[q][j][3] * v[q][j][3]); } }
#pragma unroll
            for (int o = 1; o < 64; o <<= 1)
#pragma unroll
                for (int q = 0; q < 4; ++q) { s1[q] += __shfl_xor(s1[q], o); s2[q] += __shfl_xor(s2[q], o); }
#pragma unroll
            for (int q = 0; q < 4; ++q) {
                const float mu = s1[q] * (1.0f / 1024.0f), var = fmaxf(s2[q] * (1.0f / 1024.0f) - mu * mu, 0.f), rstd = rsqrtf(var + LN_EPS);
                const size_t off = (size_t)(t0 + wave * 4 + q) * 1024 + 8 * lane;
#pragma unroll
                for (int hf = 0; hf < 2; ++hf) { const u32x4 sg = sgv[q][hf];
                    const f32x4 y0 = (v[q][2 * hf] - mu) * rstd * gg[2 * hf] + bbv[2 * hf], y1 = (v[q][2 * hf + 1] - mu) * rstd * gg[2 * hf + 1] + bbv[2 * hf + 1]; u32x4 o;
                    o.x = pg8::cvt_pk_bf16(pg8::silu(y0[0]) * pg8::bflo(sg.x), pg8::silu(y0[1]) * pg8::bfhi(sg.x));
                    o.y = pg8::cvt_pk_bf16(pg8::silu(y0[2]) * pg8::bflo(sg.y), pg8::silu(y0[3]) * pg8::bfhi(sg.y));
                    o.z = pg8::cvt_pk_bf16(pg8::silu(y1[0]) * pg8::bflo(sg.z), pg8::silu(y1[1]) * pg8::bfhi(sg.z));
                    o.w = pg8::cvt_pk_bf16(pg8::silu(y1[2]) * pg8::bflo(sg.w), pg8::silu(y1[3]) * pg8::bfhi(sg.w));
                    *(u32x4*)(Y + off + 512 * hf) = o; }
            }
        }
        __syncthreads();
    }
}
__device__ __forceinline__ void fcum_phase(LAS unsigned char* lds, const bf16_t* hb, const bf16_t* Wf, const float* P, const float* fbias, float* cumloc, float* ctot, int vcu, int G, const int tid, const int mtok) {
    const int lane = tid & 63, wave = __builtin_amdgcn_readfirstlane(tid >> 6);
    LAS float* part = (LAS float*)lds;
    LAS float* lf = part + 2 * 64 * 17;
    for (int ch = vcu; ch < mtok / 64; ch += G) {
        f32x4 pq[2][4];
#pragma unroll
        for (int e = 0; e < 2; ++e) { const f32x4* pp = (const f32x4*)(P + (size_t)(ch * 64 + ((tid + 512 * e) >> 4)) * 16); pq[e][0] = pp[0]; pq[e][1] = pp[1]; pq[e][2] = pp[2]; pq[e][3] = pp[3]; }
        {
            const int tg = wave & 3, kh = wave >> 2, tok0 = ch * 64 + tg * 16;
            const bf16_t* ap = hb + (size_t)(tok0 + (lane & 15)) * 1024 + kh * 512 + 8 * (lane >> 4);
            const bf16_t* bp = Wf + (size_t)(lane & 15) * 1024 + kh * 512 + 8 * (lane >> 4);
            bf16x8_t av[16], bv[16];
#pragma unroll
            for (int ks = 0; ks < 16; ++ks) { av[ks] = *(const bf16x8_t*)(ap + ks * 32); bv[ks] = *(const bf16x8_t*)(bp + ks * 32); }
            f32x4 acc = (f32x4){0.f, 0.f, 0.f, 0.f};
#pragma unroll
            for (int ks = 0; ks < 16; ++ks) acc = __builtin_amdgcn_mfma_f32_16x16x32_bf16(av[ks], bv[ks], acc, 0, 0, 0);
#pragma unroll
            for (int r = 0; r < 4; ++r) part[(kh * 64 + tg * 16 + 4 * (lane >> 4) + r) * 17 + (lane & 15)] = acc[r];
        }
        __syncthreads();
#pragma unroll
        for (int e = 0; e < 2; ++e) {
            const int idx = tid + 512 * e, tl = idx >> 4, h = idx & 15;
            const f32x4 p0 = pq[e][0], p1 = pq[e][1], p2 = pq[e][2], p3 = pq[e][3];
            const float ss = ((p0[0] + p0[1]) + (p0[2] + p0[3])) + ((p1[0] + p1[1]) + (p1[2] + p1[3])) + ((p2[0] + p2[1]) + (p2[2] + p2[3])) + ((p3[0] + p3[1]) + (p3[2] + p3[3]));
            const float x = (part[tl * 17 + h] + part[(64 + tl) * 17 + h]) * rsqrtf(ss * (1.0f / 1024.0f) + RMS_EPS) + fbias[h];
            lf[tl * 17 + h] = (fminf(x, 0.f) - log1pf(__expf(-fabsf(x)))) * LOG2E; }
        __syncthreads();
#pragma unroll
        for (int e = 0; e < 2; ++e) {
            const int h = 2 * wave + e; float c = lf[lane * 17 + h];
#pragma unroll
            for (int o = 1; o < 64; o <<= 1) { const float nn = __shfl_up(c, o); if (lane >= o) c += nn; }
            const int b = ch / (SEQ / 64), cc = ch % (SEQ / 64);
            cumloc[((size_t)(b * NHEADS + h)) * SEQ + cc * 64 + lane] = c;
            if (lane == 63) ctot[(size_t)ch * 16 + h] = c; }
        __syncthreads();
    }
}
constexpr int SSM_OFF_BM = 0, SSM_OFF_PW = 65536, SSM_OFF_KT = SSM_OFF_PW + 2560, SSM_OFF_CM = SSM_OFF_KT + 8704, SSM_GS = SSM_OFF_CM + 65536;
constexpr size_t WS_SSM_PN = 13 * MiB;
static_assert(WS_SSM + (size_t)NGRP * SSM_GS <= WS_SSM_PN && SSM_GS <= MISC_OFF, "ssm tables");

__device__ __forceinline__ f32x4 cmul2(const f32x4 a, const f32x4 x) { return (f32x4){a[0] * x[0] - a[1] * x[1], a[0] * x[1] + a[1] * x[0], a[2] * x[2] - a[3] * x[3], a[2] * x[3] + a[3] * x[2]}; }
template <int CTRL> __device__ __forceinline__ float dpp_f(float v) { return __builtin_bit_cast(float, __builtin_amdgcn_update_dpp(0, __builtin_bit_cast(int, v), CTRL, 0xf, 0xf, true)); }
template <int CTRL> __device__ __forceinline__ f32x4 dpp4(const f32x4 v) { return (f32x4){dpp_f<CTRL>(v[0]), dpp_f<CTRL>(v[1]), dpp_f<CTRL>(v[2]), dpp_f<CTRL>(v[3])}; }

__device__ __forceinline__ void ssm_tables(const Args& a, LAS unsigned char* lds, int vcu, int G, const int tid) {
    const float* log_dt = a.in[14]; const float* a_re = a.in[15]; const float* a_im = a.in[16]; const float* b_re = a.in[17]; const float* b_im = a.in[18];
    const float* c_re = a.in[19]; const float* c_im = a.in[20];
    LAS float* pw = (LAS float*)lds;
    LAS float* bb = pw + 17 * 64 * 2;
    LAS float* big = bb + 64 * 17 * 2;
    LAS float* cc = big + 21 * 64 * 2;
    LAS float* zz = cc + 16 * 65 * 2;
    for (int unit = vcu; unit < 4 * NGRP; unit += G) {
        const int g = unit >> 2, sub = unit & 3;
        __syncthreads();
        if (tid < 64) {
            const int p = tid; const double dt = exp((double)log_dt[g]);
            const float are = a_re[g * 64 + p], aim = a_im[g * 64 + p], x = are * (float)dt;
            double ang = (double)aim * dt; ang -= 6.283185307179586 * rint(ang * 0.15915494309189535);
            float sn, cs, sh, ch; sincosf((float)ang, &sn, &cs); sincosf(0.5f * (float)ang, &sh, &ch);
            const float em1 = expm1f(x), mag = em1 + 1.0f, abr = mag * cs, abi = mag * sn;
            const float nr = em1 * cs - 2.0f * sh * sh, ni = mag * sn, den = are * are + aim * aim;
            zz[p * 2] = (nr * are + ni * aim) / den; zz[p * 2 + 1] = (ni * are - nr * aim) / den;
            float pr = 1.0f, pi = 0.0f;
#pragma unroll
            for (int l = 0; l <= 16; ++l) { pw[(l * 64 + p) * 2] = pr; pw[(l * 64 + p) * 2 + 1] = pi; const float t = pr * abr - pi * abi; pi = pr * abi + pi * abr; pr = t; }
            float qr = pw[(16 * 64 + p) * 2], qi = pw[(16 * 64 + p) * 2 + 1]; const float ar16 = qr, ai16 = qi;
#pragma unroll
            for (int d = 0; d < 5; ++d) { big[(d * 64 + p) * 2] = qr; big[(d * 64 + p) * 2 + 1] = qi; const float t = qr * qr - qi * qi; qi = 2.0f * qr * qi; qr = t; }
            qr = 1.0f; qi = 0.0f;
#pragma unroll
            for (int n = 0; n < 16; ++n) { big[((5 + n) * 64 + p) * 2] = qr; big[((5 + n) * 64 + p) * 2 + 1] = qi; const float t = qr * ar16 - qi * ai16; qi = qr * ai16 + qi * ar16; qr = t; }
        } else {
            for (int job = tid - 64; job < 1024; job += 448) { const int c = job >> 6, p = job & 63; cc[(c * 65 + p) * 2] = c_re[(size_t)g * 1024 + job]; cc[(c * 65 + p) * 2 + 1] = c_im[(size_t)g * 1024 + job]; }
        }
        __syncthreads();
        for (int job = tid; job < 1024; job += 512) { const int p = job >> 4, c = job & 15; const float zr = zz[p * 2], zi = zz[p * 2 + 1];
            const float br = b_re[(size_t)g * 1024 + job], bi = b_im[(size_t)g * 1024 + job];
            bb[(p * 17 + c) * 2] = zr * br - zi * bi; bb[(p * 17 + c) * 2 + 1] = zr * bi + zi * br; }
        __syncthreads();
        unsigned char* gb = a.ws + WS_SSM + (size_t)g * SSM_GS;
        for (int job = tid; job < 1024; job += 512) {
            const int fl = job >> 6, l = job & 63, rt = 2 * sub + (fl >> 3), s = fl & 7, R = 16 * rt + (l & 15), p = R >> 1, part = R & 1, j = 2 * s + (l >> 5), c0 = 8 * ((l >> 4) & 1);
            const float pr = pw[((15 - j) * 64 + p) * 2], pi = pw[((15 - j) * 64 + p) * 2 + 1]; float v[8];
#pragma unroll
            for (int e = 0; e < 8; ++e) { const float xr = bb[(p * 17 + c0 + e) * 2], xi = bb[(p * 17 + c0 + e) * 2 + 1]; v[e] = part ? (pr * xi + pi * xr) : (pr * xr - pi * xi); }
            *(u32x4*)(gb + SSM_OFF_BM + ((rt * 8 + s) * 64 + l) * 16) = (u32x4){pk2(v[0], v[1]), pk2(v[2], v[3]), pk2(v[4], v[5]), pk2(v[6], v[7])}; }
        for (int job = tid; job < 1024; job += 512) {
            const int fl = job >> 6, l = job & 63, i = 4 * sub + (fl >> 2), s = fl & 3, c = l & 15, q = l >> 4; float v[8];
#pragma unroll
            for (int e = 0; e < 8; ++e) { const int R = 16 * (2 * s + (e >> 2)) + 4 * q + (e & 3), p = R >> 1, part = R & 1;
                const float cr = cc[(c * 65 + p) * 2], ci = cc[(c * 65 + p) * 2 + 1], pr = pw[((i + 1) * 64 + p) * 2], pi = pw[((i + 1) * 64 + p) * 2 + 1];
                v[e] = part ? -(cr * pi + ci * pr) : (cr * pr - ci * pi); }
            *(u32x4*)(gb + SSM_OFF_CM + ((i * 4 + s) * 64 + l) * 16) = (u32x4){pk2(v[0], v[1]), pk2(v[2], v[3]), pk2(v[4], v[5]), pk2(v[6], v[7])}; }
        for (int idx = sub + 4 * tid; idx < 17 * 256; idx += 2048) {
            const int lagi = idx >> 8, c = (idx >> 4) & 15, c2 = idx & 15; float acc = 0.f;
            if (lagi > 0) {
#pragma unroll 16
                for (int p = 0; p < 64; ++p) { const float cr = cc[(c * 65 + p) * 2], ci = cc[(c * 65 + p) * 2 + 1], pr = pw[((lagi - 1) * 64 + p) * 2], pi = pw[((lagi - 1) * 64 + p) * 2 + 1];
                    const float tr = cr * pr - ci * pi, ti = cr * pi + ci * pr; acc += tr * bb[(p * 17 + c2) * 2] - ti * bb[(p * 17 + c2) * 2 + 1]; }
            }
            *(bf16_t*)(gb + SSM_OFF_KT + idx * 2) = (bf16_t)f2bf_(acc); }
        if (sub == 0) for (int job = tid; job < 21 * 32; job += 512) {
            const int d = job >> 5, rt = (job >> 2) & 7, q = job & 3, p0 = 8 * rt + 2 * q;
            const f32x4 v = (f32x4){big[(d * 64 + p0) * 2], big[(d * 64 + p0) * 2 + 1], big[(d * 64 + p0 + 1) * 2], big[(d * 64 + p0 + 1) * 2 + 1]};
            if (d < 5) *(f32x4*)(gb + SSM_OFF_PW + ((d * 8 + rt) * 4 + q) * 16) = v;
            else *(f32x4*)(a.ws + WS_SSM_PN + ((((size_t)g * 8 + rt) * 16 + (d - 5)) * 4 + q) * 16) = v; }
    }
}
constexpr int SSM_OFF_EX = SSM_GS;
static_assert(SSM_OFF_EX + 8 * 128 * 4 <= MISC_OFF, "ssm exchange area");
__device__ __forceinline__ void ssm_phase(LAS unsigned char* lds, unsigned char* ws, const bf16_t* U, const float* dsk, bf16_t* GO, int vcu, int G, const int tid, const int nsub) {
    const int lane = tid & 63, wave = __builtin_amdgcn_readfirstlane(tid >> 6), n = lane & 15, q = lane >> 4;
    for (int unit = vcu; unit < nsub * NGRP; unit += G) {
        const int g = unit / nsub, sub = unit % nsub;
        __syncthreads();
        { const unsigned char* gb = ws + WS_SSM + (size_t)g * SSM_GS;
          constexpr int NFULL = SSM_GS / 8192, TAIL = SSM_GS - NFULL * 8192; u32x4 tv[NFULL + 1];
#pragma unroll
          for (int it = 0; it < NFULL; ++it) tv[it] = ((const u32x4*)(gb + it * 8192))[tid];
          tv[NFULL] = ((const u32x4*)(gb + NFULL * 8192))[tid < TAIL / 16 ? tid : 0];
#pragma unroll
          for (int it = 0; it < NFULL; ++it) ((LAS u32x4*)(lds + it * 8192))[tid] = tv[it];
          if (tid < TAIL / 16) ((LAS u32x4*)(lds + NFULL * 8192))[tid] = tv[NFULL]; }
        __syncthreads();
        const int pair = sub * 8 + wave, b = pair >> 2, seg = pair & 3;
        const LAS f32x4* PW = (const LAS f32x4*)(lds + SSM_OFF_PW);
        const f32x4* PN = (const f32x4*)(ws + WS_SSM_PN) + (size_t)g * 8 * 16 * 4;
#define A16(rt) (PW[(4 * 8 + (rt)) * 4 + QQ])
#define QQ q
        const int tokb = b * SEQ + seg * 512;
        const bf16_t* Ub = U + (size_t)tokb * 1024 + g * 16; bf16_t* Gb = GO + (size_t)tokb * 1024 + g * 16;
        unsigned uoff = (unsigned)((16 * n + (lane >> 5)) * 1024 + 8 * ((lane >> 4) & 1)), eoff = (unsigned)(16 * n * 1024 + 4 * q);
        f32x4 I0[8], I1[8];
        {
            bf16x8_t uf[8];
#pragma unroll
            for (int s = 0; s < 8; ++s) uf[s] = *(const bf16x8_t*)((Ub + (2 * s) * 1024) + uoff);
            bf16x8_t fa[2][8];
#pragma unroll
            for (int s = 0; s < 8; ++s) fa[0][s] = *(const LAS bf16x8_t*)(lds + SSM_OFF_BM + ((0 * 8 + s) * 64 + lane) * 16);
#pragma unroll
            for (int rt = 0; rt < 8; ++rt) { I0[rt] = (f32x4){0.f, 0.f, 0.f, 0.f};
                if (rt < 7) {
#pragma unroll
                    for (int s = 0; s < 8; ++s) fa[(rt + 1) & 1][s] = *(const LAS bf16x8_t*)(lds + SSM_OFF_BM + (((rt + 1) * 8 + s) * 64 + lane) * 16);
                }
                __builtin_amdgcn_sched_barrier(0);
#pragma unroll
                for (int s = 0; s < 8; ++s) I0[rt] = __builtin_amdgcn_mfma_f32_16x16x32_bf16(fa[rt & 1][s], uf[s], I0[rt], 0, 0, 0);
                __builtin_amdgcn_sched_barrier(0); }
#pragma unroll
            for (int s = 0; s < 8; ++s) uf[s] = *(const bf16x8_t*)((Ub + (256 + 2 * s) * 1024) + uoff);
#pragma unroll
            for (int s = 0; s < 8; ++s) fa[0][s] = *(const LAS bf16x8_t*)(lds + SSM_OFF_BM + ((0 * 8 + s) * 64 + lane) * 16);
#pragma unroll
            for (int rt = 0; rt < 8; ++rt) { I1[rt] = (f32x4){0.f, 0.f, 0.f, 0.f};
                if (rt < 7) {
#pragma unroll
                    for (int s = 0; s < 8; ++s) fa[(rt + 1) & 1][s] = *(const LAS bf16x8_t*)(lds + SSM_OFF_BM + (((rt + 1) * 8 + s) * 64 + lane) * 16);
                }
                __builtin_amdgcn_sched_barrier(0);
#pragma unroll
                for (int s = 0; s < 8; ++s) I1[rt] = __builtin_amdgcn_mfma_f32_16x16x32_bf16(fa[rt & 1][s], uf[s], I1[rt], 0, 0, 0);
                __builtin_amdgcn_sched_barrier(0); }
        }
#pragma unroll
        for (int rt = 0; rt < 8; ++rt) { const f32x4 an = PN[(rt * 16 + (15 - n)) * 4 + q];
            f32x4 t0 = cmul2(an, I0[rt]), t1 = cmul2(an, I1[rt]);
            t0 = t0 + dpp4<0x128>(t0); t0 = t0 + dpp4<0x124>(t0); t0 = t0 + dpp4<0x122>(t0); t0 = t0 + dpp4<0x121>(t0);
            t1 = t1 + dpp4<0x128>(t1); t1 = t1 + dpp4<0x124>(t1); t1 = t1 + dpp4<0x122>(t1); t1 = t1 + dpp4<0x121>(t1);
            const f32x4 e = cmul2(A16(rt), t0) + t1;
            if (n == 0) *(LAS f32x4*)(lds + SSM_OFF_EX + wave * 512 + (rt * 4 + q) * 16) = e; }
        __syncthreads();
#undef QQ
#define QQ qb_
        int tqb = tid; asm volatile("" : "+v"(tqb));
        const int laneb = tqb & 63, nb_ = laneb & 15, qb_ = laneb >> 4;
        unsigned uoffb = (unsigned)((16 * nb_ + (laneb >> 5)) * 1024 + 8 * ((laneb >> 4) & 1)), eoffb = (unsigned)(16 * nb_ * 1024 + 4 * qb_);
        f32x4 carry[8];
#pragma unroll
        for (int rt = 0; rt < 8; ++rt) carry[rt] = (f32x4){0.f, 0.f, 0.f, 0.f};
        for (int m = 0; m < seg; ++m) {
#pragma unroll
            for (int rt = 0; rt < 8; ++rt) { const f32x4 a16 = A16(rt); const f32x4 a32 = cmul2(a16, a16); const f32x4 e = *(const LAS f32x4*)(lds + SSM_OFF_EX + (wave - seg + m) * 512 + (rt * 4 + qb_) * 16);
                carry[rt] = cmul2(a32, carry[rt]) + e; }
        }
        __syncthreads();
        const f32x4 dv = *(const f32x4*)(dsk + g * 16 + 4 * qb_);
#pragma unroll
        for (int rt = 0; rt < 8; ++rt) *(LAS f32x4*)(lds + SSM_OFF_BM + wave * 8192 + (rt * 64 + laneb) * 16) = I1[rt];
#pragma unroll
        for (int batch = 0; batch < 2; ++batch) {
            f32x4 (&I)[8] = I0;
            asm volatile("" : "+v"(uoffb), "+v"(eoffb));
            if (batch == 1) {
#pragma unroll
                for (int rt = 0; rt < 8; ++rt) { I0[rt] = *(const LAS f32x4*)(lds + SSM_OFF_BM + wave * 8192 + (rt * 64 + laneb) * 16); carry[rt] = *(const LAS f32x4*)(lds + SSM_OFF_EX + wave * 512 + (rt * 4 + qb_) * 16); }
            }
#pragma unroll
            for (int rt = 0; rt < 8; ++rt) I[rt] = I[rt] + cmul2(PW[(0 * 8 + rt) * 4 + qb_], dpp4<0x111>(I[rt]));
#pragma unroll
            for (int rt = 0; rt < 8; ++rt) I[rt] = I[rt] + cmul2(PW[(1 * 8 + rt) * 4 + qb_], dpp4<0x112>(I[rt]));
#pragma unroll
            for (int rt = 0; rt < 8; ++rt) I[rt] = I[rt] + cmul2(PW[(2 * 8 + rt) * 4 + qb_], dpp4<0x114>(I[rt]));
#pragma unroll
            for (int rt = 0; rt < 8; ++rt) I[rt] = I[rt] + cmul2(PW[(3 * 8 + rt) * 4 + qb_], dpp4<0x118>(I[rt]));
            bf16x8_t sf[4];
#pragma unroll
            for (int s = 0; s < 4; ++s) {
                const f32x4 p0 = dpp4<0x111>(I[2 * s]) + cmul2(PN[((2 * s) * 16 + nb_) * 4 + qb_], carry[2 * s]);
                const f32x4 p1 = dpp4<0x111>(I[2 * s + 1]) + cmul2(PN[((2 * s + 1) * 16 + nb_) * 4 + qb_], carry[2 * s + 1]);
                const u32x4 w = (u32x4){pg8::cvt_pk_bf16(p0[0], p0[1]), pg8::cvt_pk_bf16(p0[2], p0[3]), pg8::cvt_pk_bf16(p1[0], p1[1]), pg8::cvt_pk_bf16(p1[2], p1[3])};
                sf[s] = __builtin_bit_cast(bf16x8_t, w);
            }
            if (batch == 0) {
#pragma unroll
                for (int rt = 0; rt < 8; ++rt) { const f32x4 last = (f32x4){__shfl(I[rt][0], 15, 16), __shfl(I[rt][1], 15, 16), __shfl(I[rt][2], 15, 16), __shfl(I[rt][3], 15, 16)};
                    const f32x4 cn = cmul2(A16(rt), carry[rt]) + last; if (nb_ == 0) *(LAS f32x4*)(lds + SSM_OFF_EX + wave * 512 + (rt * 4 + qb_) * 16) = cn; }
            }
            bf16x8_t uf[8];
#pragma unroll
            for (int s = 0; s < 8; ++s) uf[s] = *(const bf16x8_t*)((Ub + (batch * 256 + 2 * s) * 1024) + uoffb);
            uint2 uwv[16]; bf16x8_t fc[4], kt[16];
#define SSM_LDC(ii) do { _Pragma("unroll") for (int s = 0; s < 4; ++s) fc[s] = *(const LAS bf16x8_t*)(lds + SSM_OFF_CM + (((ii) * 4 + s) * 64 + laneb) * 16); } while (0)
#define SSM_LDK(f) (*(const LAS bf16x8_t*)(lds + SSM_OFF_KT + (((f) + 1 - (laneb >> 5)) * 256 + (laneb & 15) * 16 + 8 * ((laneb >> 4) & 1)) * 2))
#pragma unroll
            for (int i = 0; i < 4; ++i) uwv[i] = *(const uint2*)((Ub + (batch * 256 + i) * 1024) + eoffb);
            SSM_LDC(0); kt[0] = SSM_LDK(0);
#pragma unroll
            for (int i = 0; i < 16; ++i) {
                __builtin_amdgcn_sched_barrier(0);
                f32x4 acc = (f32x4){0.f, 0.f, 0.f, 0.f};
#pragma unroll
                for (int s = 0; s < 4; ++s) acc = __builtin_amdgcn_mfma_f32_16x16x32_bf16(fc[s], sf[s], acc, 0, 0, 0);
                __builtin_amdgcn_sched_barrier(0);
                if (i + 1 < 16) { SSM_LDC(i + 1); kt[i + 1] = SSM_LDK(i + 1); }
                if (i + 4 < 16) uwv[i + 4] = *(const uint2*)((Ub + (batch * 256 + i + 4) * 1024) + eoffb);
                __builtin_amdgcn_sched_barrier(0);
#pragma unroll
                for (int s = 0; s <= i / 2; ++s) acc = __builtin_amdgcn_mfma_f32_16x16x32_bf16(kt[i - 2 * s], uf[s], acc, 0, 0, 0);
                const uint2 uw = uwv[i];
                const float y[4] = {acc[0] + dv[0] * pg8::bflo(uw.x), acc[1] + dv[1] * pg8::bfhi(uw.x), acc[2] + dv[2] * pg8::bflo(uw.y), acc[3] + dv[3] * pg8::bfhi(uw.y)};
                float ge[4];
#pragma unroll
                for (int r = 0; r < 4; ++r) ge[r] = y[r] * pg8::sigm(1.5957691216057308f * (y[r] + 0.044715f * y[r] * y[r] * y[r]));
                *(uint2*)((Gb + (batch * 256 + i) * 1024) + eoffb) = make_uint2(pg8::cvt_pk_bf16(ge[0], ge[1]), pg8::cvt_pk_bf16(ge[2], ge[3]));
                __builtin_amdgcn_sched_barrier(0);
            }
#undef SSM_LDC
#undef SSM_LDK
        }
#undef A16
#undef QQ
    }
}

template <class Epi> __device__ __forceinline__ void run_gemm(LAS unsigned char* lds, const bf16_t* A, const bf16_t* Bt, int N, const Epi& E, int G, const int tid, const int mtok, const int lb) {
    pg8::Gemm g{A, Bt, mtok, N, 1024}; pg8::StaticOrder S; S.init(mtok, N, G, lb);
    pg8::gemm_phase<Epi, pg8::StaticOrder, true, true>(lds, g, S, E, tid);
}
__global__ void __launch_bounds__(NWAVES * 64, 2) mega_fwd(Args args) {
    extern __shared__ __attribute__((aligned(16))) unsigned char lds_raw[];
    LAS unsigned char* lds = (LAS unsigned char*)lds_raw;
    const int G = gridDim.x, bx = blockIdx.x, vcu = (G % 8 == 0) ? (bx % 8) * (G / 8) + bx / 8 : bx;
    const int wave = __builtin_amdgcn_readfirstlane((int)threadIdx.x >> 6);
#define TID() (wave * 64 + lane_id_fresh())
    const int NH = (G == 256) ? 2 : 1, hh = NH == 2 ? (bx >> 7) & 1 : 0, lb = NH == 2 ? (bx & 127) : bx, GL = G / NH;
    const int vcl = (GL % 8 == 0) ? (lb % 8) * (GL / 8) + lb / 8 : lb, ML = MTOK / NH, BL = BATCH / NH;
    unsigned char* ws = args.ws;
    bf16_t* WB = (bf16_t*)(ws + WS_W);
    const size_t ro = (size_t)hh * ML;
    bf16_t* HB = (bf16_t*)(ws + WS_HB) + ro * 1024;
    bf16_t* B1 = (bf16_t*)(ws + WS_B1) + ro * 1024; bf16_t* B2 = (bf16_t*)(ws + WS_B2) + ro * 1024; bf16_t* B3 = (bf16_t*)(ws + WS_B3) + ro * 1024; bf16_t* B4 = (bf16_t*)(ws + WS_B4) + ro * 1024; bf16_t* YB = (bf16_t*)(ws + WS_Y) + ro * 1024;
    float* P = (float*)(ws + WS_P) + ro * 16; float* cumloc = (float*)(ws + WS_CUMLOC) + (size_t)hh * BL * NHEADS * SEQ; float* ctot = (float*)(ws + WS_CTOT) + (size_t)hh * (ML / 64) * 16;
    float* outp = args.out + ro * 1024;
    const int lo = args.ph_lo, hi = args.ph_hi;
#define IN(k) (lo <= (k) && (k) < hi)
    { const int t_ = TID(); if (t_ < 64) ((LAS unsigned*)(lds + MISC_OFF))[t_] = 0u; __syncthreads(); }
    XcdBarrier bar; bar.bar = (unsigned*)ws + hh * 4096; bar.x = 0; bar.st = nullptr; bar.gsz = 0;
    if (hi - lo > 1) bar = xcd_barrier_post((unsigned*)ws + hh * 4096, (volatile LAS unsigned*)(lds + MISC_OFF + 32), TID(), (unsigned)GL);
    if (lo < 0) cg::this_grid().sync();
#define SEAM(k) do { if (IN(k) && IN((k) + 1)) xcd_barrier(bar, TID()); } while (0)
    unsigned* const flg = (unsigned*)ws + 3 * 4096;
#define FLAG_WAIT(w) do { if (TID() == 0) { XB_SPIN(xb_ld(flg + (w)) == 0u, bar.bar); } } while (0)
#define FLAG_SET(w) do { if (lb == 0 && TID() == 0) __hip_atomic_store(flg + (w), 1u, __ATOMIC_RELAXED, __HIP_MEMORY_SCOPE_AGENT); } while (0)
    if (IN(0)) {
        if (NH == 2) { if (hh == 0) p0_prologue(args, lds, vcl, GL, TID(), 0, P0_I3072, false, 0, ML);
                       else { ssm_tables(args, lds, vcl, GL, TID()); p0_prologue(args, lds, vcl, GL, TID(), P0_I3072, P0_NITEMS, true, ML, 2 * ML); } }
        else { p0_prologue(args, lds, vcu, G, TID(), 0, P0_NITEMS, true, 0, MTOK); ssm_tables(args, lds, vcu, G, TID()); }
    }
    if (IN(0) && IN(1)) { if (NH == 2 && hh == 1) FLAG_WAIT(0); xcd_barrier(bar, TID()); if (NH == 2) FLAG_SET(64 * hh); }
    if (IN(1)) { pg8::EpiConvIn E{P, B1, B2}; run_gemm(lds, HB, WB + (size_t)W_C0IN * 1024, 3072, E, GL, TID(), ML, lb); } SEAM(1);
    if (IN(2)) { conv_phase(lds, B1, B2, args.in[3], args.in[4], args.in[5], args.in[6], YB, vcl, GL, TID(), ML); } if (NH == 2 && hh == 0 && IN(2) && IN(3)) FLAG_WAIT(64); SEAM(2);
    if (IN(3)) { pg8::EpiOut E{HB, P, outp, 0}; run_gemm(lds, YB, WB + (size_t)W_C0OUT * 1024, 1024, E, GL, TID(), ML, lb); } SEAM(3);
    if (IN(4)) { pg8::EpiFoxIn E{P, B1, B3, B4, B2, args.in[10], args.in[11]}; run_gemm(lds, HB, WB + (size_t)W_FIN * 1024, 4096, E, GL, TID(), ML, lb);
                 fcum_phase(lds, HB, WB + (size_t)W_FF * 1024, P, args.in[9], cumloc, ctot, vcl, GL, TID(), ML); } SEAM(4);
    if (IN(5)) { const attn_body::AttnTensors AT{(const attn_body::bf16*)B1, (const attn_body::bf16*)B3, (const attn_body::bf16*)B4, (const attn_body::bf16*)B2, (attn_body::bf16*)YB, cumloc, ctot, args.in[10], args.in[11]};
                 const attn_body::StaticOrder S(GL, lb, BL); attn_body::attn_phase<attn_body::StaticOrder>((char*)lds_raw, AT, S, TID()); } SEAM(5);
    if (IN(6)) { pg8::EpiOut E{HB, P, outp, 0}; run_gemm(lds, YB, WB + (size_t)W_FOUT * 1024, 1024, E, GL, TID(), ML, lb); } SEAM(6);
    if (IN(7)) { pg8::EpiSsmIn E{P, B1, B2}; run_gemm(lds, HB, WB + (size_t)W_SIN * 1024, 2048, E, GL, TID(), ML, lb); } SEAM(7);
    if (IN(8)) { ssm_phase(lds, ws, B1, args.in[21], B3, vcl, GL, TID(), BL * 4 / NWAVES); } SEAM(8);
    if (IN(10)) { pg8::EpiGlu E{B3, B2, args.in[23], YB}; run_gemm(lds, B3, WB + (size_t)W_SGLU * 1024, 1024, E, GL, TID(), ML, lb); } SEAM(10);
    if (IN(11)) { pg8::EpiOut E{HB, P, outp, 0}; run_gemm(lds, YB, WB + (size_t)W_SOUT * 1024, 1024, E, GL, TID(), ML, lb); } SEAM(11);
    if (IN(12)) { pg8::EpiConvIn E{P, B1, B2}; run_gemm(lds, HB, WB + (size_t)W_C1IN * 1024, 3072, E, GL, TID(), ML, lb); } SEAM(12);
    if (IN(13)) { conv_phase(lds, B1, B2, args.in[3] + (size_t)CONV_K * 1024, args.in[4] + 1024, args.in[5] + 1024, args.in[6] + 1024, YB, vcl, GL, TID(), ML); } SEAM(13);
    if (IN(14)) { pg8::EpiOut E{HB, P, outp, 1}; run_gemm(lds, YB, WB + (size_t)W_C1OUT * 1024, 1024, E, GL, TID(), ML, lb); }
#undef IN
#undef SEAM
}

#ifndef MK_ONE_LAUNCH
#define MK_ONE_LAUNCH 1
#endif
constexpr int N_PHASES = 15;
extern "C" void kernel_launch(void* const* d_in, const int* in_sizes, int n_in, void* d_out, int out_size, void* d_ws, size_t ws_size, hipStream_t stream) {
    static int grid = 0;
    if (grid == 0) {
        if (n_in != 25 || out_size != MTOK * DMODEL || ws_size < WS_END) { fprintf(stderr, "kernel_launch: unexpected shapes (n_in %d, out %d, ws %zu)\n", n_in, out_size, ws_size); grid = -1; return; }
        int dev = 0, cus = 0, per_cu = 0;
        if (hipGetDevice(&dev) != hipSuccess || hipDeviceGetAttribute(&cus, hipDeviceAttributeMultiprocessorCount, dev) != hipSuccess) { grid = -1; return; }
        if (hipFuncSetAttribute((const void*)mega_fwd, hipFuncAttributeMaxDynamicSharedMemorySize, LDS_BYTES) != hipSuccess) { fprintf(stderr, "kernel_launch: hipFuncSetAttribute failed\n"); grid = -1; return; }
        if (hipOccupancyMaxActiveBlocksPerMultiprocessor(&per_cu, (const void*)mega_fwd, NWAVES * 64, LDS_BYTES) != hipSuccess || per_cu < 1) { fprintf(stderr, "kernel_launch: occupancy query says %d blocks per CU\n", per_cu); grid = -1; (void)hipGetLastError(); return; }
        grid = cus;
    }
    if (grid < 0) return;
    if (hipMemsetAsync(d_ws, 0, 65536, stream) != hipSuccess) { fprintf(stderr, "kernel_launch: memset failed\n"); return; }
    Args a{};
    for (int i = 0; i < 25; ++i) a.in[i] = (const float*)d_in[i];
    a.out = (float*)d_out; a.ws = (unsigned char*)d_ws;
#if MK_ONE_LAUNCH
    a.ph_lo = 0; a.ph_hi = N_PHASES;
    void* kargs[] = {&a};
    const hipError_t e = hipLaunchCooperativeKernel((const void*)mega_fwd, dim3(grid), dim3(NWAVES * 64), kargs, LDS_BYTES, stream);
    if (e != hipSuccess) fprintf(stderr, "kernel_launch: cooperative launch failed: %s (grid %d)\n", hipGetErrorString(e), grid);
#else
    for (int p = 0; p < N_PHASES; ++p) { a.ph_lo = p; a.ph_hi = p + 1; hipLaunchKernelGGL(mega_fwd, dim3(grid), dim3(NWAVES * 64), LDS_BYTES, stream, a); }
#endif
}
```

Before: 804.4 us.

## Prefetch next GEMM weights during barriers and add XCD-local barriers with affine scheduling

Several unrelated changes land together. Waves other than wave 0 now issue the first B-tile loads for the next GEMM phase while the grid barrier is pending, hiding that weight-load latency. When the CU-to-XCD mapping is regular, the barriers become XCD-local and work is remapped so each XCD keeps touching the same rows, letting producer/consumer data stay in the local L2. Smaller changes: RMS row scales are cached in LDS and reused across N tiles, sigmoid/SiLU are vectorised, the conv phase uses contiguous unit ranges, and the group-M swizzle drops from 8 to 4. The local-barrier path depends on row ownership holding exactly across phases, so a mapping mistake would be a correctness risk.

```diff
diff --git a/kernel.hip b/kernel.hip
--- a/kernel.hip
+++ b/kernel.hip
@@ -15,7 +15,7 @@
 typedef short bf16x8 __attribute__((ext_vector_type(8)));
 typedef float f32x4 __attribute__((ext_vector_type(4)));
 typedef unsigned u32x4 __attribute__((ext_vector_type(4)));
-constexpr int BM = 256, BK = 64, HALF = 128, HTB = HALF * BK * 2  , STAGE_BYTES = 8 * HTB, NXCD = 8, WGM = 8;
+constexpr int BM = 256, BK = 64, HALF = 128, HTB = HALF * BK * 2  , STAGE_BYTES = 8 * HTB, NXCD = 8, WGM = 4;
 
 __host__ __device__ __forceinline__ int lds_byte(int r, int c) { const int st = (r >> 4) * 2 + (c >> 5), rr = r & 15, cc = c & 31, ob = rr * 64 + cc * 2; return st * 1024 + (ob ^ (((ob >> 9) & 1) << 5)); }
 __host__ __device__ __forceinline__ void stage_rc(int b, int& R, int& C) { const int st = b / 1024, sb = b % 1024, swz = sb ^ (((sb >> 9) & 1) << 5); R = (st >> 1) * 16 + swz / 64; C = (st & 1) * 32 + (swz % 64) / 2; }
@@ -41,6 +41,10 @@
 typedef unsigned u32x2 __attribute__((ext_vector_type(2)));
 __device__ __forceinline__ float sigm(float x) { return __builtin_amdgcn_rcpf(1.0f + __builtin_amdgcn_exp2f(-1.4426950408889634f * x)); }
 __device__ __forceinline__ float silu(float x) { return x * sigm(x); }
+__device__ __forceinline__ f32x4 sigm4(f32x4 x) { const f32x4 t = x * -1.4426950408889634f;
+    const f32x4 d = (f32x4){__builtin_amdgcn_exp2f(t[0]), __builtin_amdgcn_exp2f(t[1]), __builtin_amdgcn_exp2f(t[2]), __builtin_amdgcn_exp2f(t[3])} + 1.0f;
+    return (f32x4){__builtin_amdgcn_rcpf(d[0]), __builtin_amdgcn_rcpf(d[1]), __builtin_amdgcn_rcpf(d[2]), __builtin_amdgcn_rcpf(d[3])}; }
+__device__ __forceinline__ f32x4 silu4(f32x4 x) { return x * sigm4(x); }
 __device__ __forceinline__ float bflo(unsigned w) { return __uint_as_float(w << 16); }
 __device__ __forceinline__ float bfhi(unsigned w) { return __uint_as_float(w & 0xffff0000u); }
 __device__ __forceinline__ void row_scales(float (&sc)[2][4], const float* P, int row0, int fq) {
@@ -51,11 +55,20 @@
             float s = (p[0] + p[1]) + (p[2] + p[3]); s += __shfl_xor(s, 16); s += __shfl_xor(s, 32);
             sc[ai][m] = rsqrtf(s * (1.0f / 1024.0f) + 1e-6f); }
 }
+struct RowScaleState { PG8_LAS float* sl; int pm; };
 struct EpiConvIn {
     static constexpr bool PERM = true, AFTER_DRAIN = false;
     const float* P; bf16_t* U; bf16_t* SG;
-    __device__ __forceinline__ void operator()(const f32x4 (&acc)[2][2][4][2], const Unit& u, int wr, int wc, int fr, int fq) const {
-        const int row0 = u.pm * BM + wr * 64 + fr; float sc[2][4]; row_scales(sc, P, row0, fq);
+    __device__ __forceinline__ void operator()(const f32x4 (&acc)[2][2][4][2], const Unit& u, int wr, int wc, int fr, int fq, RowScaleState& st) const {
+        const int row0 = u.pm * BM + wr * 64 + fr; float sc[2][4];
+        {
+            PG8_LAS f32x4* sl = (PG8_LAS f32x4*)(st.sl + ((wr * 64 + fq * 16 + fr) * 8));
+            if (u.pm != st.pm) { row_scales(sc, P, row0, fq); st.pm = u.pm;
+                if (wc == 0) { sl[0] = (f32x4){sc[0][0], sc[0][1], sc[0][2], sc[0][3]}; sl[1] = (f32x4){sc[1][0], sc[1][1], sc[1][2], sc[1][3]}; } }
+            else { const f32x4 s0 = sl[0], s1 = sl[1];
+#pragma unroll
+                for (int m = 0; m < 4; ++m) { sc[0][m] = s0[m]; sc[1][m] = s1[m]; } }
+        }
         if (u.pn < 8) {
             bf16_t* base = U + u.pn * 128 + wc * 32 + 8 * fq;
 #pragma unroll
@@ -63,8 +76,8 @@
 #pragma unroll
                 for (int m = 0; m < 4; ++m) { const float s = sc[ai][m];
                     const f32x4 a0 = acc[ai][0][m][0] * s, a1 = acc[ai][0][m][1] * s, b0 = acc[ai][1][m][0] * s, b1 = acc[ai][1][m][1] * s; u32x4 w;
-                    w.x = cvt_pk_bf16(a0[0] * sigm(b0[0]), a0[1] * sigm(b0[1])); w.y = cvt_pk_bf16(a0[2] * sigm(b0[2]), a0[3] * sigm(b0[3]));
-                    w.z = cvt_pk_bf16(a1[0] * sigm(b1[0]), a1[1] * sigm(b1[1])); w.w = cvt_pk_bf16(a1[2] * sigm(b1[2]), a1[3] * sigm(b1[3]));
+                    const f32x4 y0 = a0 * sigm4(b0), y1 = a1 * sigm4(b1);
+                    w.x = cvt_pk_bf16(y0[0], y0[1]); w.y = cvt_pk_bf16(y0[2], y0[3]); w.z = cvt_pk_bf16(y1[0], y1[1]); w.w = cvt_pk_bf16(y1[2], y1[3]);
                     *(u32x4*)(base + (size_t)(row0 + ai * HALF + m * 16) * 1024) = w; }
         } else {
             bf16_t* base = SG + (u.pn - 8) * 256 + wc * 32 + 8 * fq;
@@ -73,8 +86,8 @@
 #pragma unroll
                 for (int m = 0; m < 4; ++m) { const float s = sc[ai][m];
 #pragma unroll
-                    for (int bj = 0; bj < 2; ++bj) { const f32x4 v0 = acc[ai][bj][m][0] * s, v1 = acc[ai][bj][m][1] * s; u32x4 w;
-                        w.x = cvt_pk_bf16(silu(v0[0]), silu(v0[1])); w.y = cvt_pk_bf16(silu(v0[2]), silu(v0[3])); w.z = cvt_pk_bf16(silu(v1[0]), silu(v1[1])); w.w = cvt_pk_bf16(silu(v1[2]), silu(v1[3]));
+                    for (int bj = 0; bj < 2; ++bj) { const f32x4 v0 = silu4(acc[ai][bj][m][0] * s), v1 = silu4(acc[ai][bj][m][1] * s); u32x4 w;
+                        w.x = cvt_pk_bf16(v0[0], v0[1]); w.y = cvt_pk_bf16(v0[2], v0[3]); w.z = cvt_pk_bf16(v1[0], v1[1]); w.w = cvt_pk_bf16(v1[2], v1[3]);
                         *(u32x4*)(base + (size_t)(row0 + ai * HALF + m * 16) * 1024 + bj * HALF) = w; } }
         }
     }
@@ -82,8 +95,16 @@
 struct EpiFoxIn {
     static constexpr bool PERM = true, AFTER_DRAIN = false;
     const float* P; bf16_t* Q; bf16_t* K; bf16_t* V; bf16_t* SG; const float* qg; const float* kg;
-    __device__ __forceinline__ void operator()(const f32x4 (&acc)[2][2][4][2], const Unit& u, int wr, int wc, int fr, int fq) const {
-        const int row0 = u.pm * BM + wr * 64 + fr; float sc[2][4]; row_scales(sc, P, row0, fq);
+    __device__ __forceinline__ void operator()(const f32x4 (&acc)[2][2][4][2], const Unit& u, int wr, int wc, int fr, int fq, RowScaleState& st) const {
+        const int row0 = u.pm * BM + wr * 64 + fr; float sc[2][4];
+        {
+            PG8_LAS f32x4* sl = (PG8_LAS f32x4*)(st.sl + ((wr * 64 + fq * 16 + fr) * 8));
+            if (u.pm != st.pm) { row_scales(sc, P, row0, fq); st.pm = u.pm;
+                if (wc == 0) { sl[0] = (f32x4){sc[0][0], sc[0][1], sc[0][2], sc[0][3]}; sl[1] = (f32x4){sc[1][0], sc[1][1], sc[1][2], sc[1][3]}; } }
+            else { const f32x4 s0 = sl[0], s1 = sl[1];
+#pragma unroll
+                for (int m = 0; m < 4; ++m) { sc[0][m] = s0[m]; sc[1][m] = s1[m]; } }
+        }
         const int sec = u.pn >> 2, colb = (4 * (u.pn & 3) + wc) * 64 + 8 * fq;
         if (sec < 2) {
             const float* g = sec == 0 ? qg : kg; bf16_t* dst = (sec == 0 ? Q : K) + colb; const float post = sec == 0 ? 0.125f * 1.4426950408889634f : 1.0f;
@@ -114,7 +135,7 @@
                 for (int m = 0; m < 4; ++m) { const float s = sc[ai][m];
 #pragma unroll
                     for (int bj = 0; bj < 2; ++bj) { f32x4 v0 = acc[ai][bj][m][0] * s, v1 = acc[ai][bj][m][1] * s;
-                        if (sec == 3) { v0 = (f32x4){silu(v0[0]), silu(v0[1]), silu(v0[2]), silu(v0[3])}; v1 = (f32x4){silu(v1[0]), silu(v1[1]), silu(v1[2]), silu(v1[3])}; }
+                        if (sec == 3) { v0 = silu4(v0); v1 = silu4(v1); }
                         u32x4 w; w.x = cvt_pk_bf16(v0[0], v0[1]); w.y = cvt_pk_bf16(v0[2], v0[3]); w.z = cvt_pk_bf16(v1[0], v1[1]); w.w = cvt_pk_bf16(v1[2], v1[3]);
                         *(u32x4*)(dst + (size_t)(row0 + ai * HALF + m * 16) * 1024 + 32 * bj) = w; } }
         }
@@ -123,8 +144,16 @@
 struct EpiSsmIn {
     static constexpr bool PERM = true, AFTER_DRAIN = false;
     const float* P; bf16_t* U; bf16_t* SG;
-    __device__ __forceinline__ void operator()(const f32x4 (&acc)[2][2][4][2], const Unit& u, int wr, int wc, int fr, int fq) const {
-        const int row0 = u.pm * BM + wr * 64 + fr; float sc[2][4]; row_scales(sc, P, row0, fq);
+    __device__ __forceinline__ void operator()(const f32x4 (&acc)[2][2][4][2], const Unit& u, int wr, int wc, int fr, int fq, RowScaleState& st) const {
+        const int row0 = u.pm * BM + wr * 64 + fr; float sc[2][4];
+        {
+            PG8_LAS f32x4* sl = (PG8_LAS f32x4*)(st.sl + ((wr * 64 + fq * 16 + fr) * 8));
+            if (u.pm != st.pm) { row_scales(sc, P, row0, fq); st.pm = u.pm;
+                if (wc == 0) { sl[0] = (f32x4){sc[0][0], sc[0][1], sc[0][2], sc[0][3]}; sl[1] = (f32x4){sc[1][0], sc[1][1], sc[1][2], sc[1][3]}; } }
+            else { const f32x4 s0 = sl[0], s1 = sl[1];
+#pragma unroll
+                for (int m = 0; m < 4; ++m) { sc[0][m] = s0[m]; sc[1][m] = s1[m]; } }
+        }
         const bool gate = u.pn >= 4; bf16_t* dst = (gate ? SG : U) + (u.pn & 3) * 256 + wc * 32 + 8 * fq;
 #pragma unroll
         for (int ai = 0; ai < 2; ++ai)
@@ -132,7 +161,7 @@
             for (int m = 0; m < 4; ++m) { const float s = sc[ai][m];
 #pragma unroll
                 for (int bj = 0; bj < 2; ++bj) { f32x4 v0 = acc[ai][bj][m][0] * s, v1 = acc[ai][bj][m][1] * s;
-                    if (gate) { v0 = (f32x4){silu(v0[0]), silu(v0[1]), silu(v0[2]), silu(v0[3])}; v1 = (f32x4){silu(v1[0]), silu(v1[1]), silu(v1[2]), silu(v1[3])}; }
+                    if (gate) { v0 = silu4(v0); v1 = silu4(v1); }
                     u32x4 w; w.x = cvt_pk_bf16(v0[0], v0[1]); w.y = cvt_pk_bf16(v0[2], v0[3]); w.z = cvt_pk_bf16(v1[0], v1[1]); w.w = cvt_pk_bf16(v1[2], v1[3]);
                     *(u32x4*)(dst + (size_t)(row0 + ai * HALF + m * 16) * 1024 + bj * HALF) = w; } }
     }
@@ -140,7 +169,7 @@
 struct EpiOut {
     static constexpr bool PERM = true, AFTER_DRAIN = false;
     bf16_t* hb; float* P; float* out; int last;
-    __device__ __forceinline__ void operator()(const f32x4 (&acc)[2][2][4][2], const Unit& u, int wr, int wc, int fr, int fq) const {
+    __device__ __forceinline__ void operator()(const f32x4 (&acc)[2][2][4][2], const Unit& u, int wr, int wc, int fr, int fq, RowScaleState& st) const {
         const int row0 = u.pm * BM + wr * 64 + fr, col0 = u.pn * BM + wc * 32 + 8 * fq;
 #pragma unroll
         for (int ai = 0; ai < 2; ++ai)
@@ -159,7 +188,7 @@
 struct EpiGlu {
     static constexpr bool PERM = true, AFTER_DRAIN = false;
     const bf16_t* G; const bf16_t* SG; const float* bias; bf16_t* Y;
-    __device__ __forceinline__ void operator()(const f32x4 (&acc)[2][2][4][2], const Unit& u, int wr, int wc, int fr, int fq) const {
+    __device__ __forceinline__ void operator()(const f32x4 (&acc)[2][2][4][2], const Unit& u, int wr, int wc, int fr, int fq, RowScaleState& st) const {
         const int row0 = u.pm * BM + wr * 64 + fr, col0 = u.pn * BM + wc * 32 + 8 * fq;
         f32x4 bv[2][2];
 #pragma unroll
@@ -174,16 +203,32 @@
                 for (int bj = 0; bj < 2; ++bj) { const size_t off = (size_t)(row0 + ai * HALF + m * 16) * 1024 + col0 + bj * HALF;
                     const u32x4 gq = *(const u32x4*)(G + off), sq = *(const u32x4*)(SG + off);
                     const f32x4 t0 = acc[ai][bj][m][0] + bv[bj][0], t1 = acc[ai][bj][m][1] + bv[bj][1]; u32x4 w;
-                    w.x = cvt_pk_bf16(bflo(gq.x) * sigm(t0[0]) * bflo(sq.x), bfhi(gq.x) * sigm(t0[1]) * bfhi(sq.x));
-                    w.y = cvt_pk_bf16(bflo(gq.y) * sigm(t0[2]) * bflo(sq.y), bfhi(gq.y) * sigm(t0[3]) * bfhi(sq.y));
-                    w.z = cvt_pk_bf16(bflo(gq.z) * sigm(t1[0]) * bflo(sq.z), bfhi(gq.z) * sigm(t1[1]) * bfhi(sq.z));
-                    w.w = cvt_pk_bf16(bflo(gq.w) * sigm(t1[2]) * bflo(sq.w), bfhi(gq.w) * sigm(t1[3]) * bfhi(sq.w));
+                    const f32x4 g0 = (f32x4){bflo(gq.x), bfhi(gq.x), bflo(gq.y), bfhi(gq.y)}, g1 = (f32x4){bflo(gq.z), bfhi(gq.z), bflo(gq.w), bfhi(gq.w)};
+                    const f32x4 s0 = (f32x4){bflo(sq.x), bfhi(sq.x), bflo(sq.y), bfhi(sq.y)}, s1 = (f32x4){bflo(sq.z), bfhi(sq.z), bflo(sq.w), bfhi(sq.w)};
+                    const f32x4 y0 = g0 * sigm4(t0) * s0, y1 = g1 * sigm4(t1) * s1;
+                    w.x = cvt_pk_bf16(y0[0], y0[1]); w.y = cvt_pk_bf16(y0[2], y0[3]); w.z = cvt_pk_bf16(y1[0], y1[1]); w.w = cvt_pk_bf16(y1[2], y1[3]);
                     *(u32x4*)(Y + off) = w; }
     }
 };
 
+template <bool PERM> __device__ __forceinline__ void gemm_prefetch_b(PG8_LAS unsigned char* lds, const bf16_t* Bt, int M, int N, int K, int G, int c, const int tid) {
+    StaticOrder S; S.init(M, N, G, c); Unit u; if (!S.next(0, u)) return;
+    const int wid = __builtin_amdgcn_readfirstlane(tid >> 6), lane = tid & 63;
+    const size_t hstep = (size_t)HALF * K * 2;
+    const char* cB = (const char*)Bt + (size_t)u.pn * 2 * hstep;
+#pragma unroll
+    for (int e = 0; e < 2; ++e) {
+        if (e == 1 && wid != 1) break;
+        const int w = e ? 0 : wid, t = w * 64 + lane;
+#pragma unroll
+        for (int h = 0; h < 2; ++h)
+#pragma unroll
+            for (int i = 0; i < 2; ++i) { int R, C; stage_rc(t * 16 + i * 8192, R, C); const int Rb = PERM ? ((R & ~31) + perm32(R & 31)) : R;
+                __builtin_amdgcn_global_load_lds((const unsigned*)(cB + h * hstep + (size_t)(unsigned)(Rb * K + C) * 2u), (PG8_LAS unsigned*)(lds + (4 + h) * HTB + w * 1024 + i * 8192), 16, 0, 0); }
+    }
+}
 template <class Epi, class Sched, bool ALIGN_EPI = false, bool SP2 = false>
-__device__ __forceinline__ void gemm_phase(PG8_LAS unsigned char* lds, const Gemm g, const Sched& S, const Epi& E, const int tid) {
+__device__ __forceinline__ void gemm_phase(PG8_LAS unsigned char* lds, const Gemm g, const Sched& S, const Epi& E, const int tid, const bool bpre = false) {
     const int wid = __builtin_amdgcn_readfirstlane(tid >> 6), lane = tid & 63, wr = wid >> 2, wc = wid & 3, fr = lane & 15, fq = lane >> 4;
     const int K = g.K, nt = K / BK;
     unsigned voffA[2], voffB[2];
@@ -207,7 +252,7 @@
 #define PG8_WAIT_L(n) asm volatile("s_waitcnt lgkmcnt(" #n ")" ::: "memory")
 #define PG8_BAR __builtin_amdgcn_s_barrier()
 #define PG8_SCHED __builtin_amdgcn_sched_barrier(0)
-    Unit cur, nxt; int ui = 0;
+    Unit cur, nxt; int ui = 0; RowScaleState rss; rss.sl = (PG8_LAS float*)(lds + STAGE_BYTES); rss.pm = -1;
     if (!S.next(0, cur)) return;
     f32x4 acc[2][2][4][2];
 #pragma unroll
@@ -222,7 +267,8 @@
     const char* cA = (const char*)g.A + (size_t)cur.pm * tstep; const char* cB = (const char*)g.Bt + (size_t)cur.pn * tstep;
     S.a_ready(cur);
     if constexpr (SP2) {
-        PG8_STAGE(PG8_SB(0, 0), cB, voffB); PG8_STAGE(PG8_SB(0, 1), cB + hstep, voffB); PG8_STAGE(PG8_SA(0, 0), cA, voffA); PG8_STAGE(PG8_SA(0, 1), cA + hstep, voffA);
+        if (!bpre) { PG8_STAGE(PG8_SB(0, 0), cB, voffB); PG8_STAGE(PG8_SB(0, 1), cB + hstep, voffB); }
+        PG8_STAGE(PG8_SA(0, 0), cA, voffA); PG8_STAGE(PG8_SA(0, 1), cA + hstep, voffA);
         if (wr == 1) PG8_BAR;
         PG8_WAIT_V(2); PG8_BAR;
         PG8_STAGE(PG8_SB(1, 0), cB + kstep, voffB); PG8_STAGE(PG8_SA(1, 0), cA + kstep, voffA); PG8_STAGE(PG8_SB(1, 1), cB + hstep + kstep, voffB);
@@ -272,7 +318,7 @@
             }
         }
         if constexpr (ALIGN_EPI) { if (wr == 0) PG8_BAR; }
-        if constexpr (!Epi::AFTER_DRAIN) { E(acc, cur, wr, wc, fr, fq); S.done(cur); }
+        if constexpr (!Epi::AFTER_DRAIN) { E(acc, cur, wr, wc, fr, fq, rss); S.done(cur); }
         if (!has_next) break;
 #pragma unroll
         for (int a = 0; a < 2; ++a)
@@ -605,33 +651,41 @@
 
 __device__ __forceinline__ XcdBarrier xcd_barrier_post(unsigned* bar, volatile LAS unsigned* st, const int tid, unsigned gsz) {
     XcdBarrier b; b.bar = bar; b.x = xb_xcc_id(); b.st = st; b.gsz = gsz;
-    if (tid == 0) (void)xb_add(&bar[XB_XCNT(b.x)], 1u);
+    if (tid == 0) st[2] = xb_add(&bar[XB_XCNT(b.x)], 1u);
     return b;
 }
-__device__ __forceinline__ void xcd_barrier_complete(unsigned* bar, unsigned x, unsigned& nloc, unsigned& nx, const unsigned G) {
-    unsigned sum, cnt, mine, sp = 0u;
+__device__ __forceinline__ void xcd_barrier_complete(unsigned* bar, unsigned x, unsigned& nloc, unsigned& nx, const unsigned G, unsigned& regular) {
+    unsigned sum, cnt, mine, sp = 0u, reg;
     for (;;) {
-        sum = 0u; cnt = 0u; mine = 0u;
-#pragma unroll
-        for (unsigned j = 0; j < 16; ++j) { const unsigned c = xb_ld(&bar[XB_XCNT(j)]); sum += c; cnt += (c > 0u) ? 1u : 0u; mine = (j == x) ? c : mine; }
+        sum = 0u; cnt = 0u; mine = 0u; reg = 1u;
+#pragma unroll
+        for (unsigned j = 0; j < 16; ++j) { const unsigned c = xb_ld(&bar[XB_XCNT(j)]); sum += c; cnt += (c > 0u) ? 1u : 0u; mine = (j == x) ? c : mine; reg &= (c == (j < 8u ? G / 8u : 0u)) ? 1u : 0u; }
         if (sum == G) break;
         __builtin_amdgcn_s_sleep(1);
         if ((++sp & 255u) == 0u) { if (xb_ld(&bar[XB_TMO])) break; if (sp > XB_SPIN_CAP) { atomicAdd(&bar[XB_TMO], 1u); break; } }
     }
-    nloc = mine > 0u ? mine : 1u; nx = cnt > 0u ? cnt : 1u;
-}
-
-__device__ __forceinline__ void xcd_barrier(const XcdBarrier& b, const int tid) {
+    nloc = mine > 0u ? mine : 1u; nx = cnt > 0u ? cnt : 1u; regular = (sum == G && (G % 8u) == 0u) ? reg : 0u;
+}
+
+struct XbNoHook { __device__ __forceinline__ void operator()() const {} };
+template <class Hook = XbNoHook>
+__device__ __forceinline__ void xcd_barrier(const XcdBarrier& b, const int tid, const bool local = false, const Hook& hook = Hook()) {
     asm volatile("s_waitcnt vmcnt(0)" ::: "memory");
     __syncthreads();
+    if (__builtin_amdgcn_readfirstlane(tid >> 6) != 0) hook();
     if (tid == 0) {
         unsigned* bar = b.bar;
         __builtin_amdgcn_s_waitcnt(0);
         unsigned nloc = b.st[0], nx = b.st[1];
-        if (nloc == 0u) { xcd_barrier_complete(bar, b.x, nloc, nx, b.gsz); b.st[0] = nloc; b.st[1] = nx; }
+        if (nloc == 0u) { unsigned regular; xcd_barrier_complete(bar, b.x, nloc, nx, b.gsz, regular); b.st[0] = nloc; b.st[1] = nx; b.st[3] = regular; }
         const unsigned old = xb_add(&bar[XB_XSUB(b.x)], 1u);
         const unsigned gen = old / nloc;
-        if (old + 1u == (gen + 1u) * nloc) {
+        if (local) {
+            if (old + 1u == (gen + 1u) * nloc) xb_add(&bar[XB_XGEN(b.x)], 1u);
+            else XB_SPIN((int)(xb_ld(&bar[XB_XGEN(b.x)]) - gen) <= 0, bar);
+            __builtin_amdgcn_fence(__ATOMIC_ACQUIRE, "agent");
+            asm volatile("s_waitcnt vmcnt(0)" ::: "memory");
+        } else if (const unsigned nf = b.st[4]; (b.st[4] = nf + 1u), old + 1u == (gen + 1u) * nloc) {
             __builtin_amdgcn_fence(__ATOMIC_RELEASE, "agent");
             asm volatile("s_waitcnt vmcnt(0)" ::: "memory");
             const unsigned og = xb_add(&bar[XB_TOP], 1u);
@@ -642,7 +696,7 @@
             xb_add(&bar[XB_XGEN(b.x)], 1u);
             asm volatile("s_waitcnt vmcnt(0)" ::: "memory");
         } else {
-            XB_SPIN(xb_ld(&bar[XB_XGEN(b.x)]) == gen, bar);
+            XB_SPIN((int)(xb_ld(&bar[XB_TOPGEN]) - nf) <= 0, bar);
             __builtin_amdgcn_fence(__ATOMIC_ACQUIRE, "agent");
             asm volatile("s_waitcnt vmcnt(0)" ::: "memory");
         }
@@ -725,7 +779,8 @@
     for (int j = 0; j < CONV_K; ++j) w[j] = *(const f32x2*)(cw + (size_t)j * 1024 + 2 * tid);
     const f32x2 bias = *(const f32x2*)(cb + 2 * tid);
     LAS float* tile = (LAS float*)lds;
-    for (int unit = vcu; unit < mtok / 32; unit += G) {
+    const int nunit = mtok / 32, per = (nunit % G == 0) ? nunit / G : 0;
+    for (int ui = 0, unit = per ? vcu * per : vcu; unit < nunit && (per == 0 || ui < per); ++ui, unit = per ? unit + 1 : unit + G) {
         const int t0 = unit * 32, seq0 = t0 & ~(SEQ - 1);
 
         f32x2 out[32];
@@ -1042,9 +1097,9 @@
     }
 }
 
-template <class Epi> __device__ __forceinline__ void run_gemm(LAS unsigned char* lds, const bf16_t* A, const bf16_t* Bt, int N, const Epi& E, int G, const int tid, const int mtok, const int lb) {
+template <class Epi> __device__ __forceinline__ void run_gemm(LAS unsigned char* lds, const bf16_t* A, const bf16_t* Bt, int N, const Epi& E, int G, const int tid, const int mtok, const int lb, const bool bpre = false) {
     pg8::Gemm g{A, Bt, mtok, N, 1024}; pg8::StaticOrder S; S.init(mtok, N, G, lb);
-    pg8::gemm_phase<Epi, pg8::StaticOrder, true, true>(lds, g, S, E, tid);
+    pg8::gemm_phase<Epi, pg8::StaticOrder, true, true>(lds, g, S, E, tid, bpre);
 }
 __global__ void __launch_bounds__(NWAVES * 64, 2) mega_fwd(Args args) {
     extern __shared__ __attribute__((aligned(16))) unsigned char lds_raw[];
@@ -1068,6 +1123,10 @@
     if (hi - lo > 1) bar = xcd_barrier_post((unsigned*)ws + hh * 4096, (volatile LAS unsigned*)(lds + MISC_OFF + 32), TID(), (unsigned)GL);
     if (lo < 0) cg::this_grid().sync();
 #define SEAM(k) do { if (IN(k) && IN((k) + 1)) xcd_barrier(bar, TID()); } while (0)
+#define SEAM_L(k) do { if (IN(k) && IN((k) + 1)) xcd_barrier(bar, TID(), affine); } while (0)
+#define SEAM_B(k, loc, wrow, n) do { if (IN(k) && IN((k) + 1)) { const bf16_t* bt_ = WB + (size_t)(wrow) * 1024; const int n_ = (n); \
+        xcd_barrier(bar, TID(), (loc), [&]() { pg8::gemm_prefetch_b<true>(lds, bt_, ML, n_, 1024, GL, lb2, TID()); }); } } while (0)
+#define BPRE(k) (IN(k) && IN((k) + 1))
     unsigned* const flg = (unsigned*)ws + 3 * 4096;
 #define FLAG_WAIT(w) do { if (TID() == 0) { XB_SPIN(xb_ld(flg + (w)) == 0u, bar.bar); } } while (0)
 #define FLAG_SET(w) do { if (lb == 0 && TID() == 0) __hip_atomic_store(flg + (w), 1u, __ATOMIC_RELAXED, __HIP_MEMORY_SCOPE_AGENT); } while (0)
@@ -1077,23 +1136,32 @@
         else { p0_prologue(args, lds, vcu, G, TID(), 0, P0_NITEMS, true, 0, MTOK); ssm_tables(args, lds, vcu, G, TID()); }
     }
     if (IN(0) && IN(1)) { if (NH == 2 && hh == 1) FLAG_WAIT(0); xcd_barrier(bar, TID()); if (NH == 2) FLAG_SET(64 * hh); }
-    if (IN(1)) { pg8::EpiConvIn E{P, B1, B2}; run_gemm(lds, HB, WB + (size_t)W_C0IN * 1024, 3072, E, GL, TID(), ML, lb); } SEAM(1);
-    if (IN(2)) { conv_phase(lds, B1, B2, args.in[3], args.in[4], args.in[5], args.in[6], YB, vcl, GL, TID(), ML); } if (NH == 2 && hh == 0 && IN(2) && IN(3)) FLAG_WAIT(64); SEAM(2);
-    if (IN(3)) { pg8::EpiOut E{HB, P, outp, 0}; run_gemm(lds, YB, WB + (size_t)W_C0OUT * 1024, 1024, E, GL, TID(), ML, lb); } SEAM(3);
-    if (IN(4)) { pg8::EpiFoxIn E{P, B1, B3, B4, B2, args.in[10], args.in[11]}; run_gemm(lds, HB, WB + (size_t)W_FIN * 1024, 4096, E, GL, TID(), ML, lb);
-                 fcum_phase(lds, HB, WB + (size_t)W_FF * 1024, P, args.in[9], cumloc, ctot, vcl, GL, TID(), ML); } SEAM(4);
+    bool affine = false; int lb2 = lb, vcl2 = vcl;
+    if (IN(0) && IN(1) && NH == 2) {
+        volatile LAS unsigned* st_ = (volatile LAS unsigned*)(lds + MISC_OFF + 32);
+        const unsigned reg_ = __builtin_amdgcn_readfirstlane(st_[3]), rank_ = __builtin_amdgcn_readfirstlane(st_[2]);
+        if (reg_ != 0u && rank_ < (unsigned)(GL / 8) && bar.x < 8u) { affine = true; lb2 = (int)(rank_ * 8u + bar.x); vcl2 = (lb2 % 8) * (GL / 8) + lb2 / 8; }
+    }
+    if (IN(1)) { pg8::EpiConvIn E{P, B1, B2}; run_gemm(lds, HB, WB + (size_t)W_C0IN * 1024, 3072, E, GL, TID(), ML, lb2); } SEAM(1);
+    if (IN(2)) { conv_phase(lds, B1, B2, args.in[3], args.in[4], args.in[5], args.in[6], YB, vcl2, GL, TID(), ML); } if (NH == 2 && hh == 0 && IN(2) && IN(3)) FLAG_WAIT(64); SEAM_B(2, affine, W_C0OUT, 1024);
+    if (IN(3)) { pg8::EpiOut E{HB, P, outp, 0}; run_gemm(lds, YB, WB + (size_t)W_C0OUT * 1024, 1024, E, GL, TID(), ML, lb2, BPRE(2)); } SEAM_B(3, affine, W_FIN, 4096);
+    if (IN(4)) { pg8::EpiFoxIn E{P, B1, B3, B4, B2, args.in[10], args.in[11]}; run_gemm(lds, HB, WB + (size_t)W_FIN * 1024, 4096, E, GL, TID(), ML, lb2, BPRE(3));
+                 fcum_phase(lds, HB, WB + (size_t)W_FF * 1024, P, args.in[9], cumloc, ctot, vcl2, GL, TID(), ML); } SEAM(4);
     if (IN(5)) { const attn_body::AttnTensors AT{(const attn_body::bf16*)B1, (const attn_body::bf16*)B3, (const attn_body::bf16*)B4, (const attn_body::bf16*)B2, (attn_body::bf16*)YB, cumloc, ctot, args.in[10], args.in[11]};
-                 const attn_body::StaticOrder S(GL, lb, BL); attn_body::attn_phase<attn_body::StaticOrder>((char*)lds_raw, AT, S, TID()); } SEAM(5);
-    if (IN(6)) { pg8::EpiOut E{HB, P, outp, 0}; run_gemm(lds, YB, WB + (size_t)W_FOUT * 1024, 1024, E, GL, TID(), ML, lb); } SEAM(6);
-    if (IN(7)) { pg8::EpiSsmIn E{P, B1, B2}; run_gemm(lds, HB, WB + (size_t)W_SIN * 1024, 2048, E, GL, TID(), ML, lb); } SEAM(7);
-    if (IN(8)) { ssm_phase(lds, ws, B1, args.in[21], B3, vcl, GL, TID(), BL * 4 / NWAVES); } SEAM(8);
-    if (IN(10)) { pg8::EpiGlu E{B3, B2, args.in[23], YB}; run_gemm(lds, B3, WB + (size_t)W_SGLU * 1024, 1024, E, GL, TID(), ML, lb); } SEAM(10);
-    if (IN(11)) { pg8::EpiOut E{HB, P, outp, 0}; run_gemm(lds, YB, WB + (size_t)W_SOUT * 1024, 1024, E, GL, TID(), ML, lb); } SEAM(11);
-    if (IN(12)) { pg8::EpiConvIn E{P, B1, B2}; run_gemm(lds, HB, WB + (size_t)W_C1IN * 1024, 3072, E, GL, TID(), ML, lb); } SEAM(12);
-    if (IN(13)) { conv_phase(lds, B1, B2, args.in[3] + (size_t)CONV_K * 1024, args.in[4] + 1024, args.in[5] + 1024, args.in[6] + 1024, YB, vcl, GL, TID(), ML); } SEAM(13);
-    if (IN(14)) { pg8::EpiOut E{HB, P, outp, 1}; run_gemm(lds, YB, WB + (size_t)W_C1OUT * 1024, 1024, E, GL, TID(), ML, lb); }
+                 const attn_body::StaticOrder S(GL, lb2, BL); attn_body::attn_phase<attn_body::StaticOrder>((char*)lds_raw, AT, S, TID()); } SEAM_B(5, false, W_FOUT, 1024);
+    if (IN(6)) { pg8::EpiOut E{HB, P, outp, 0}; run_gemm(lds, YB, WB + (size_t)W_FOUT * 1024, 1024, E, GL, TID(), ML, lb2, BPRE(5)); } SEAM_B(6, affine, W_SIN, 2048);
+    if (IN(7)) { pg8::EpiSsmIn E{P, B1, B2}; run_gemm(lds, HB, WB + (size_t)W_SIN * 1024, 2048, E, GL, TID(), ML, lb2, BPRE(6)); } SEAM(7);
+    if (IN(8)) { ssm_phase(lds, ws, B1, args.in[21], B3, vcl2, GL, TID(), BL * 4 / NWAVES); } SEAM_B(8, false, W_SGLU, 1024);
+    if (IN(10)) { pg8::EpiGlu E{B3, B2, args.in[23], YB}; run_gemm(lds, B3, WB + (size_t)W_SGLU * 1024, 1024, E, GL, TID(), ML, lb2, BPRE(8)); } SEAM_B(10, affine, W_SOUT, 1024);
+    if (IN(11)) { pg8::EpiOut E{HB, P, outp, 0}; run_gemm(lds, YB, WB + (size_t)W_SOUT * 1024, 1024, E, GL, TID(), ML, lb2, BPRE(10)); } SEAM_B(11, affine, W_C1IN, 3072);
+    if (IN(12)) { pg8::EpiConvIn E{P, B1, B2}; run_gemm(lds, HB, WB + (size_t)W_C1IN * 1024, 3072, E, GL, TID(), ML, lb2, BPRE(11)); } SEAM(12);
+    if (IN(13)) { conv_phase(lds, B1, B2, args.in[3] + (size_t)CONV_K * 1024, args.in[4] + 1024, args.in[5] + 1024, args.in[6] + 1024, YB, vcl2, GL, TID(), ML); } SEAM_B(13, affine, W_C1OUT, 1024);
+    if (IN(14)) { pg8::EpiOut E{HB, P, outp, 1}; run_gemm(lds, YB, WB + (size_t)W_C1OUT * 1024, 1024, E, GL, TID(), ML, lb2, BPRE(13)); }
 #undef IN
 #undef SEAM
+#undef SEAM_L
+#undef SEAM_B
+#undef BPRE
 }
 
 #ifndef MK_ONE_LAUNCH
```

New measurement: 778.9 us. 1.03x faster.
